# Optimization experiments

Measured on AMD Instinct MI355X. Metric: run time of the kernel, lower is better.

The kernel has to match this reference:

```python
"""One inference step (DEPTH layers) of a hybrid causal decoder: parallel head groups
(Conformer convolution group + RWKV-7 time-mix group) sharing one combined input projection
and one output projection, then cross-attention into 256 memory tokens, then a gated
ConvFFN; every sub-layer is sandwich RMS-normalised.

Inputs
  x_prompt      (BATCH, SEQ, D_MODEL)          new sequences, positions 0..SEQ-1
  x_sample      (DEC_BATCH, DEC_SEQ, D_MODEL)  new tokens at positions PAST_LEN..PAST_LEN+DEC_SEQ-1
  cache_mem_k   (DEPTH, DEC_BATCH, N_MEM, XA_HEADS, XA_HEAD_DIM)  memory keys (contiguous)
  cache_mem_v   (DEPTH, DEC_BATCH, N_MEM, XA_HEADS, XA_HEAD_DIM)  memory values (contiguous)
  state_conv    (DEPTH, DEC_BATCH, CONV_WIDTH-1, C_CONV)          last 30 GLU outputs (conv group)
  state_shift   (DEPTH, DEC_BATCH, N_RWKV_COLS)                   previous token's projected RWKV columns
  state_wkv     (DEPTH, DEC_BATCH, RWKV_HEADS, RWKV_HEAD_DIM, RWKV_HEAD_DIM)  RWKV-7 matrix state [value, key]
  state_ffn     (DEPTH, DEC_BATCH, FFN_CONV_WIDTH-1, 2*D_FF)      last 2 up-projected FFN rows
  mem_prompt    (BATCH, N_MEM, D_MODEL)        memory tokens of the prompt requests
  then per-layer weights with a leading DEPTH axis.

Output tuple
  (y_prompt (BATCH,SEQ,D_MODEL), y_sample (DEC_BATCH,DEC_SEQ,D_MODEL),
   new_conv_prompt (DEPTH,BATCH,CONV_WIDTH-1,C_CONV), new_conv_sample (DEPTH,DEC_BATCH,CONV_WIDTH-1,C_CONV),
   new_shift_prompt (DEPTH,BATCH,N_RWKV_COLS), new_shift_sample (DEPTH,DEC_BATCH,N_RWKV_COLS),
   new_wkv_prompt (DEPTH,BATCH,H,N,N), new_wkv_sample (DEPTH,DEC_BATCH,H,N,N),
   new_ffn_prompt (DEPTH,BATCH,FFN_CONV_WIDTH-1,2*D_FF), new_ffn_sample (DEPTH,DEC_BATCH,FFN_CONV_WIDTH-1,2*D_FF),
   new_mem_k_prompt (DEPTH,BATCH,N_MEM,XA_HEADS,XA_HEAD_DIM), new_mem_v_prompt (same))
"""
import jax, jax.numpy as jnp
from jax import lax

D_MODEL = 2048
BATCH = 4
SEQ = 2048
DEPTH = 1
DEC_BATCH = 128
DEC_SEQ = 8

MIX_WIDTH = D_MODEL
C_CONV = MIX_WIDTH // 2
CONV_WIDTH = 31
RWKV_HEAD_DIM = 64
RWKV_WIDTH = MIX_WIDTH - C_CONV
RWKV_HEADS = RWKV_WIDTH // RWKV_HEAD_DIM
DECAY_LORA = 96
A_LORA = 96
GATE_LORA = 256
N_RWKV_COLS = 3 * RWKV_WIDTH + DECAY_LORA + A_LORA + GATE_LORA
N_IN_COLS = 2 * C_CONV + N_RWKV_COLS
N_MEM = 256
XA_HEADS = 4
XA_HEAD_DIM = D_MODEL // XA_HEADS
D_FF = 11 * D_MODEL // 4
FFN_CONV_WIDTH = 3
RMS_EPS = 1e-6
LN_EPS = 1e-5
GN_EPS = 64e-5


def rms_norm(x, g):
    xf = x.astype(jnp.float32)
    y = xf * lax.rsqrt(jnp.mean(xf * xf, axis=-1, keepdims=True) + RMS_EPS)
    return (y * g.astype(jnp.float32)).astype(x.dtype)


def layer_norm(x, g, b):
    xf = x.astype(jnp.float32)
    mu = jnp.mean(xf, axis=-1, keepdims=True)
    var = jnp.mean(jnp.square(xf - mu), axis=-1, keepdims=True)
    y = (xf - mu) * lax.rsqrt(var + LN_EPS) * g.astype(jnp.float32) + b.astype(jnp.float32)
    return y.astype(x.dtype)


def causal_dwconv(u, past, w, bias):
    k = w.shape[0]
    t = u.shape[1]
    full = jnp.concatenate([past.astype(u.dtype), u], axis=1)
    wf = w.astype(jnp.float32)
    acc = bias.astype(jnp.float32)
    for j in range(k):
        acc = acc + full[:, j:j + t].astype(jnp.float32) * wf[j]
    return acc.astype(u.dtype), full[:, t:]


def wkv_step(S, inp):
    r, w, k, v, a, b = inp
    sa = jnp.einsum('bhij,bhj->bhi', S, a)
    S = S * w[:, :, None, :] + sa[..., None] * b[:, :, None, :] + v[..., None] * k[:, :, None, :]
    y = jnp.einsum('bhij,bhj->bhi', S, r)
    return S, y


def rwkv7_mix(xs, wkv, p):
    f32 = jnp.float32
    b_, t_ = xs.shape[:2]
    W = RWKV_WIDTH
    heads = lambda z: z.reshape(b_, t_, RWKV_HEADS, RWKV_HEAD_DIM)
    r = xs[..., :W].astype(f32)
    k = xs[..., W:2 * W].astype(f32)
    v = xs[..., 2 * W:3 * W].astype(f32)
    o = 3 * W
    wd = xs[..., o:o + DECAY_LORA]
    ad = xs[..., o + DECAY_LORA:o + DECAY_LORA + A_LORA]
    gd = xs[..., o + DECAY_LORA + A_LORA:]
    w_log = -jax.nn.softplus(-(p['w0'] + jnp.tanh(wd) @ p['w_lora']).astype(f32)) - 0.5
    decay = jnp.exp(-jnp.exp(w_log))
    a = jax.nn.sigmoid((p['a0'] + ad @ p['a_lora']).astype(f32))
    g = (jax.nn.sigmoid(gd) @ p['g_lora']).astype(f32)
    kk = heads(k * p['k_k'].astype(f32))
    kk = kk / jnp.maximum(jnp.sqrt(jnp.sum(kk * kk, axis=-1, keepdims=True)), 1e-12)
    k = k * (1.0 + (a - 1.0) * p['k_a'].astype(f32))
    rh, kh, vh, ah = heads(r), heads(k), heads(v), heads(a)
    seq = tuple(jnp.moveaxis(z, 1, 0) for z in (rh, heads(decay), kh, vh, -kk, kk * ah))
    S_new, ys = lax.scan(wkv_step, wkv.astype(f32), seq)
    y = jnp.moveaxis(ys, 0, 1)
    mu = jnp.mean(y, axis=-1, keepdims=True)
    var = jnp.mean(jnp.square(y - mu), axis=-1, keepdims=True)
    yn = ((y - mu) * lax.rsqrt(var + GN_EPS)).reshape(b_, t_, W)
    yn = yn * p['ln_x_g'].astype(f32) + p['ln_x_b'].astype(f32)
    bonus = jnp.sum(rh * kh * heads(jnp.broadcast_to(p['r_k'].astype(f32), r.shape)), axis=-1, keepdims=True) * vh
    out = (yn + bonus.reshape(b_, t_, W)) * g
    return out.astype(xs.dtype), S_new


def memory_kv(mem, p):
    b_ = mem.shape[0]
    m = rms_norm(mem, p['norm_mem'])
    k = (m @ p['w_k']).reshape(b_, N_MEM, XA_HEADS, XA_HEAD_DIM)
    v = (m @ p['w_v']).reshape(b_, N_MEM, XA_HEADS, XA_HEAD_DIM)
    return k, v


def trunk_layer(x, mem_k, mem_v, conv_buf, shift, wkv, ffn_buf, p):
    b_, t_ = x.shape[:2]
    h = rms_norm(x, p['norm_mix_pre'])
    proj = h @ p['w_in']
    glu = proj[..., :C_CONV] * jax.nn.sigmoid(proj[..., C_CONV:2 * C_CONV])
    cv, new_conv = causal_dwconv(glu, conv_buf, p['conv_dw'], p['conv_dw_b'])
    cv = jax.nn.silu(layer_norm(cv, p['conv_ln_g'], p['conv_ln_b']))
    pr = proj[..., 2 * C_CONV:]
    prev = jnp.concatenate([shift[:, None].astype(pr.dtype), pr[:, :-1]], axis=1)
    xs = pr + (prev - pr) * p['rwkv_mu']
    new_shift = pr[:, -1]
    rw, new_wkv = rwkv7_mix(xs, wkv, p)
    mix = jnp.concatenate([cv, rw.astype(cv.dtype)], axis=-1) @ p['w_out']
    x = x + rms_norm(mix, p['norm_mix_post'])
    h = rms_norm(x, p['norm_xa_pre'])
    q = (h @ p['w_q']).reshape(b_, t_, XA_HEADS, XA_HEAD_DIM)
    s = jnp.einsum('bthd,bmhd->bhtm', q, mem_k.astype(q.dtype)).astype(jnp.float32) * (XA_HEAD_DIM ** -0.5)
    attn = jax.nn.softmax(s, axis=-1).astype(x.dtype)
    o = jnp.einsum('bhtm,bmhd->bthd', attn, mem_v.astype(x.dtype)).reshape(b_, t_, XA_HEADS * XA_HEAD_DIM)
    x = x + rms_norm(o @ p['w_o'], p['norm_xa_post'])
    h = rms_norm(x, p['norm_ffn_pre'])
    up = h @ p['w_up']
    uc, new_ffn = causal_dwconv(up, ffn_buf, p['ffn_dw'], p['ffn_dw_b'])
    act = jax.nn.silu(uc[..., :D_FF]) * uc[..., D_FF:]
    x = x + rms_norm(act @ p['w_down'], p['norm_ffn_post'])
    return x, new_conv, new_shift, new_wkv, new_ffn


def setup_inputs(seed: int = 0) -> dict:
    key = jax.random.key(seed)
    ks = iter(jax.random.split(key, 64))
    nrm = lambda shape, s=1.0: jax.random.normal(next(ks), shape, jnp.float32) * s
    gain = lambda n: 1.0 + nrm((DEPTH, n), 0.05)
    L = DEPTH
    return {
        'x_prompt': nrm((BATCH, SEQ, D_MODEL)),
        'x_sample': nrm((DEC_BATCH, DEC_SEQ, D_MODEL)),
        'cache_mem_k': nrm((L, DEC_BATCH, N_MEM, XA_HEADS, XA_HEAD_DIM)),
        'cache_mem_v': nrm((L, DEC_BATCH, N_MEM, XA_HEADS, XA_HEAD_DIM)),
        'state_conv': nrm((L, DEC_BATCH, CONV_WIDTH - 1, C_CONV), 0.5),
        'state_shift': nrm((L, DEC_BATCH, N_RWKV_COLS)),
        'state_wkv': nrm((L, DEC_BATCH, RWKV_HEADS, RWKV_HEAD_DIM, RWKV_HEAD_DIM), 0.1),
        'state_ffn': nrm((L, DEC_BATCH, FFN_CONV_WIDTH - 1, 2 * D_FF)),
        'mem_prompt': nrm((BATCH, N_MEM, D_MODEL)),
        'norm_mix_pre': gain(D_MODEL),
        'w_in': nrm((L, D_MODEL, N_IN_COLS), D_MODEL ** -0.5),
        'conv_dw': nrm((L, CONV_WIDTH, C_CONV), CONV_WIDTH ** -0.5),
        'conv_dw_b': nrm((L, C_CONV), 0.02),
        'conv_ln_g': gain(C_CONV),
        'conv_ln_b': nrm((L, C_CONV), 0.02),
        'rwkv_mu': jax.random.uniform(next(ks), (L, N_RWKV_COLS), jnp.float32),
        'w0': jax.random.uniform(next(ks), (L, RWKV_WIDTH), jnp.float32, -6.0, 1.0),
        'w_lora': nrm((L, DECAY_LORA, RWKV_WIDTH), 0.1 * DECAY_LORA ** -0.5),
        'a0': nrm((L, RWKV_WIDTH), 0.1),
        'a_lora': nrm((L, A_LORA, RWKV_WIDTH), 0.1 * A_LORA ** -0.5),
        'g_lora': nrm((L, GATE_LORA, RWKV_WIDTH), GATE_LORA ** -0.5),
        'k_k': 0.85 + nrm((L, RWKV_WIDTH), 0.05),
        'k_a': 1.0 + nrm((L, RWKV_WIDTH), 0.05),
        'r_k': nrm((L, RWKV_WIDTH), 0.1),
        'ln_x_g': gain(RWKV_WIDTH),
        'ln_x_b': nrm((L, RWKV_WIDTH), 0.02),
        'w_out': nrm((L, MIX_WIDTH, D_MODEL), MIX_WIDTH ** -0.5),
        'norm_mix_post': gain(D_MODEL),
        'norm_xa_pre': gain(D_MODEL),
        'norm_mem': gain(D_MODEL),
        'w_q': nrm((L, D_MODEL, XA_HEADS * XA_HEAD_DIM), D_MODEL ** -0.5),
        'w_k': nrm((L, D_MODEL, XA_HEADS * XA_HEAD_DIM), D_MODEL ** -0.5),
        'w_v': nrm((L, D_MODEL, XA_HEADS * XA_HEAD_DIM), D_MODEL ** -0.5),
        'w_o': nrm((L, XA_HEADS * XA_HEAD_DIM, D_MODEL), (XA_HEADS * XA_HEAD_DIM) ** -0.5),
        'norm_xa_post': gain(D_MODEL),
        'norm_ffn_pre': gain(D_MODEL),
        'w_up': nrm((L, D_MODEL, 2 * D_FF), D_MODEL ** -0.5),
        'ffn_dw': nrm((L, FFN_CONV_WIDTH, 2 * D_FF), FFN_CONV_WIDTH ** -0.5),
        'ffn_dw_b': nrm((L, 2 * D_FF), 0.02),
        'w_down': nrm((L, D_FF, D_MODEL), D_FF ** -0.5),
        'norm_ffn_post': gain(D_MODEL),
    }


def reference(x_prompt, x_sample, cache_mem_k, cache_mem_v, state_conv, state_shift, state_wkv, state_ffn,
              mem_prompt, norm_mix_pre, w_in, conv_dw, conv_dw_b, conv_ln_g, conv_ln_b, rwkv_mu, w0, w_lora,
              a0, a_lora, g_lora, k_k, k_a, r_k, ln_x_g, ln_x_b, w_out, norm_mix_post, norm_xa_pre, norm_mem,
              w_q, w_k, w_v, w_o, norm_xa_post, norm_ffn_pre, w_up, ffn_dw, ffn_dw_b, w_down, norm_ffn_post):
    bp = x_prompt.shape[0]
    dt = x_prompt.dtype
    yp, ys = x_prompt, x_sample
    conv_p, conv_s, shift_p, shift_s, wkv_p, wkv_s, ffn_p, ffn_s, memk_p, memv_p = ([] for _ in range(10))
    for l in range(DEPTH):
        p = {'norm_mix_pre': norm_mix_pre[l], 'w_in': w_in[l], 'conv_dw': conv_dw[l], 'conv_dw_b': conv_dw_b[l],
             'conv_ln_g': conv_ln_g[l], 'conv_ln_b': conv_ln_b[l], 'rwkv_mu': rwkv_mu[l], 'w0': w0[l],
             'w_lora': w_lora[l], 'a0': a0[l], 'a_lora': a_lora[l], 'g_lora': g_lora[l], 'k_k': k_k[l],
             'k_a': k_a[l], 'r_k': r_k[l], 'ln_x_g': ln_x_g[l], 'ln_x_b': ln_x_b[l], 'w_out': w_out[l],
             'norm_mix_post': norm_mix_post[l], 'norm_xa_pre': norm_xa_pre[l], 'norm_mem': norm_mem[l],
             'w_q': w_q[l], 'w_k': w_k[l], 'w_v': w_v[l], 'w_o': w_o[l], 'norm_xa_post': norm_xa_post[l],
             'norm_ffn_pre': norm_ffn_pre[l], 'w_up': w_up[l], 'ffn_dw': ffn_dw[l], 'ffn_dw_b': ffn_dw_b[l],
             'w_down': w_down[l], 'norm_ffn_post': norm_ffn_post[l]}
        mk, mv = memory_kv(mem_prompt, p)
        yp, c1, s1, w1, f1 = trunk_layer(
            yp, mk, mv,
            jnp.zeros((bp, CONV_WIDTH - 1, C_CONV), dt),
            jnp.zeros((bp, N_RWKV_COLS), dt),
            jnp.zeros((bp, RWKV_HEADS, RWKV_HEAD_DIM, RWKV_HEAD_DIM), jnp.float32),
            jnp.zeros((bp, FFN_CONV_WIDTH - 1, 2 * D_FF), dt), p)
        ys, c2, s2, w2, f2 = trunk_layer(ys, cache_mem_k[l], cache_mem_v[l], state_conv[l], state_shift[l],
                                         state_wkv[l], state_ffn[l], p)
        conv_p.append(c1); conv_s.append(c2); shift_p.append(s1); shift_s.append(s2)
        wkv_p.append(w1); wkv_s.append(w2); ffn_p.append(f1); ffn_s.append(f2)
        memk_p.append(mk); memv_p.append(mv)
    return (yp, ys, jnp.stack(conv_p), jnp.stack(conv_s), jnp.stack(shift_p), jnp.stack(shift_s),
            jnp.stack(wkv_p), jnp.stack(wkv_s), jnp.stack(ffn_p), jnp.stack(ffn_s),
            jnp.stack(memk_p), jnp.stack(memv_p))
```

## Files before the change

### kernel.hip

```cpp
#include <hip/hip_runtime.h>
#include <hip/hip_cooperative_groups.h>
#include <cstdio>
#include <cstdint>
namespace cg = cooperative_groups;
constexpr int D = 2048, MP = 8192, MS = 1024, M = MP + MS, SEQ = 2048, TS = 8, NBP = 4, NBS = 128;
constexpr int CC = 1024, CW = 31, RW = 1024, RH = 16, HD = 64;
constexpr int NRC = 3520, NRCP = 3584, NINP = 5632;
constexpr int NMEM = 256, XH = 4, XD = 512, DFF = 5632, DFF2 = 11264;
namespace pg8 {
#define PG8_LAS __attribute__((address_space(3)))
typedef unsigned short bf16_t;
typedef short bf16x8 __attribute__((ext_vector_type(8)));
typedef float f32x4 __attribute__((ext_vector_type(4)));
typedef unsigned u32x4 __attribute__((ext_vector_type(4)));
constexpr int BM = 256, BK = 64, HALF = 128, HTB = HALF * BK * 2  , STAGE_BYTES = 8 * HTB, NXCD = 8, WGM = 8;

__host__ __device__ __forceinline__ int lds_byte(int r, int c) { const int st = (r >> 4) * 2 + (c >> 5), rr = r & 15, cc = c & 31, ob = rr * 64 + cc * 2; return st * 1024 + (ob ^ (((ob >> 9) & 1) << 5)); }
__host__ __device__ __forceinline__ void stage_rc(int b, int& R, int& C) { const int st = b / 1024, sb = b % 1024, swz = sb ^ (((sb >> 9) & 1) << 5); R = (st >> 1) * 16 + swz / 64; C = (st & 1) * 32 + (swz % 64) / 2; }
__host__ __device__ __forceinline__ int perm32(int rho) { const int n = rho >> 4, i = rho & 15; return 8 * (i >> 2) + 4 * n + (i & 3); }

struct Unit { int pm, pn; };
struct Gemm { const bf16_t* A; const bf16_t* Bt; int M, N, K; };

struct StaticOrder {
    int nM, nN, nwg, G, c;
    __host__ __device__ void init(int M, int N, int G_, int c_) { nM = M / BM; nN = N / BM; nwg = nM * nN; G = G_; c = c_; }
    __host__ __device__ bool next(int i, Unit& u) const {
        const long L = (long)i * G + c; if (L >= nwg) return false;
        int wgid = (int)L; { const int q = nwg / NXCD, r = nwg % NXCD, xcd = wgid % NXCD, off = wgid / NXCD; wgid = (xcd < r ? xcd * (q + 1) : r * (q + 1) + (xcd - r) * q) + off; }
        const int nig = WGM * nN, gid = wgid / nig, fm = gid * WGM, gsz = (nM - fm) < WGM ? (nM - fm) : WGM;
        u.pm = fm + ((wgid % nig) % gsz); u.pn = (wgid % nig) / gsz; return true;
    }
    __device__ __forceinline__ void a_ready(const Unit&) const {}
    __device__ __forceinline__ void done(const Unit&) const {}
};

__device__ __forceinline__ unsigned cvt_pk_bf16(float lo, float hi) { unsigned r; asm volatile("v_cvt_pk_bf16_f32 %0, %1, %2" : "=v"(r) : "v"(lo), "v"(hi)); return r; }
typedef float f32x2 __attribute__((ext_vector_type(2)));
typedef unsigned u32x2 __attribute__((ext_vector_type(2)));
struct EpiIn {
    static constexpr bool PERM = true, AFTER_DRAIN = false;
    bf16_t* glu; bf16_t* pr; float* oconv_p; float* oconv_s; float* oshift_p; float* oshift_s;
    __device__ __forceinline__ void operator()(const f32x4 (&acc)[2][2][4][2], const Unit& u, int wr, int wc, int fr, int fq) const {
        const int row0 = u.pm * BM + wr * 64 + fr;
        if (u.pn < 8) {
#pragma unroll
            for (int ai = 0; ai < 2; ++ai)
#pragma unroll
                for (int m = 0; m < 4; ++m) {
                    const int row = row0 + ai * HALF + m * 16;
                    float* cdst = nullptr;
                    if (row < MP) { const int t = row & (SEQ - 1); if (t >= SEQ - 30) cdst = oconv_p + (size_t)((row >> 11) * 30 + (t - (SEQ - 30))) * CC; }
                    else { const int rs = row - MP; cdst = oconv_s + (size_t)((rs >> 3) * 30 + 22 + (rs & 7)) * CC; }
#pragma unroll
                    for (int bj = 0; bj < 2; ++bj) {
                        const int cgl = 16 * (8 * u.pn + 4 * bj + wc) + 4 * fq;
                        const f32x4 a = acc[ai][bj][m][0], g = acc[ai][bj][m][1];
                        f32x4 v;
#pragma unroll
                        for (int e = 0; e < 4; ++e) v[e] = a[e] / (1.0f + __expf(-g[e]));
                        u32x2 w; w.x = cvt_pk_bf16(v[0], v[1]); w.y = cvt_pk_bf16(v[2], v[3]);
                        *(u32x2*)(glu + (size_t)row * CC + cgl) = w;
                        if (cdst) *(f32x4*)(cdst + cgl) = v;
                    }
                }
        } else {
#pragma unroll
            for (int ai = 0; ai < 2; ++ai)
#pragma unroll
                for (int m = 0; m < 4; ++m) {
                    const int row = row0 + ai * HALF + m * 16;
                    float* sdst = nullptr;
                    if (row < MP) { if ((row & (SEQ - 1)) == SEQ - 1) sdst = oshift_p + (size_t)(row >> 11) * NRC; }
                    else { const int rs = row - MP; if ((rs & 7) == 7) sdst = oshift_s + (size_t)(rs >> 3) * NRC; }
#pragma unroll
                    for (int bj = 0; bj < 2; ++bj) {
                        const int jj0 = 256 * (u.pn - 8) + 128 * bj + 32 * wc + 8 * fq;
                        const f32x4 v0 = acc[ai][bj][m][0], v1 = acc[ai][bj][m][1];
                        u32x4 w; w.x = cvt_pk_bf16(v0[0], v0[1]); w.y = cvt_pk_bf16(v0[2], v0[3]); w.z = cvt_pk_bf16(v1[0], v1[1]); w.w = cvt_pk_bf16(v1[2], v1[3]);
                        *(u32x4*)(pr + (size_t)row * NRCP + jj0) = w;
                        if (sdst && jj0 < NRC) { *(f32x4*)(sdst + jj0) = v0; *(f32x4*)(sdst + jj0 + 4) = v1; }
                    }
                }
        }
    }
};
struct EpiKV {
    static constexpr bool PERM = false, AFTER_DRAIN = false;
    float* ok; float* ov; bf16_t* kb; bf16_t* vt;
    __device__ __forceinline__ void operator()(const f32x4 (&acc)[2][2][4][2], const Unit& u, int wr, int wc, int fr, int fq) const {
        const int row0 = u.pm * BM + wr * 64 + fr;
#pragma unroll
        for (int ai = 0; ai < 2; ++ai)
#pragma unroll
            for (int m = 0; m < 4; ++m) {
                const int r = row0 + ai * HALF + m * 16;
#pragma unroll
                for (int bj = 0; bj < 2; ++bj)
#pragma unroll
                    for (int n = 0; n < 2; ++n) {
                        const int c = 256 * u.pn + 128 * bj + 32 * wc + 16 * n + 4 * fq;
                        const f32x4 v = acc[ai][bj][m][n];
                        if (u.pn < 8) {
                            *(f32x4*)(ok + (size_t)r * 2048 + c) = v;
                            u32x2 w; w.x = cvt_pk_bf16(v[0], v[1]); w.y = cvt_pk_bf16(v[2], v[3]);
                            *(u32x2*)(kb + (size_t)r * 2048 + c) = w;
                        } else {
                            const int cv = c - 2048;
                            *(f32x4*)(ov + (size_t)r * 2048 + cv) = v;
                            const int b = r >> 8, key = r & 255, h = cv >> 9, d = cv & 511;
                            bf16_t* dst = vt + ((size_t)((b * 4 + h) * 512 + d)) * 256 + key;
                            const unsigned w0 = cvt_pk_bf16(v[0], v[1]), w1 = cvt_pk_bf16(v[2], v[3]);
                            dst[0] = (bf16_t)(w0 & 0xffffu); dst[256] = (bf16_t)(w0 >> 16); dst[512] = (bf16_t)(w1 & 0xffffu); dst[768] = (bf16_t)(w1 >> 16);
                        }
                    }
            }
    }
};
struct EpiF32 {
    static constexpr bool PERM = false, AFTER_DRAIN = false;
    float* C; int ldc;
    __device__ __forceinline__ void operator()(const f32x4 (&acc)[2][2][4][2], const Unit& u, int wr, int wc, int fr, int fq) const {
        const int row0 = u.pm * BM + wr * 64 + fr, col0 = u.pn * BM + wc * 32 + 4 * fq;
#pragma unroll
        for (int ai = 0; ai < 2; ++ai)
#pragma unroll
            for (int m = 0; m < 4; ++m) { float* rowp = C + (size_t)(row0 + ai * HALF + m * 16) * ldc + col0;
#pragma unroll
                for (int bj = 0; bj < 2; ++bj)
#pragma unroll
                    for (int n = 0; n < 2; ++n) *(f32x4*)(rowp + bj * HALF + n * 16) = acc[ai][bj][m][n]; }
    }
};
struct EpiBf16S {
    static constexpr bool PERM = true, AFTER_DRAIN = false;
    bf16_t* O; int ldc; float scale; float* f;
    __device__ __forceinline__ void operator()(const f32x4 (&acc)[2][2][4][2], const Unit& u, int wr, int wc, int fr, int fq) const {
        const int row0 = u.pm * BM + wr * 64 + fr, col0 = u.pn * BM + wc * 32 + 8 * fq;
#pragma unroll
        for (int ai = 0; ai < 2; ++ai)
#pragma unroll
            for (int m = 0; m < 4; ++m) {
                const int row = row0 + ai * HALF + m * 16;
                long foff = -1;
                if (f) {
                    if (row < MP) { const int t = row & (SEQ - 1); if (t >= SEQ - 2) foff = (long)((row >> 11) * 2 + (t - (SEQ - 2))) * DFF2; }
                    else { const int rs = row - MP, t = rs & 7; if (t >= 6) foff = (long)(NBP * 2 + (rs >> 3) * 2 + (t - 6)) * DFF2; }
                }
                float* fdst = f + (foff < 0 ? 0 : foff);
                bf16_t* rowp = O + (size_t)row * ldc + col0;
#pragma unroll
                for (int bj = 0; bj < 2; ++bj) {
                    const f32x4 v0 = acc[ai][bj][m][0] * scale, v1 = acc[ai][bj][m][1] * scale;
                    u32x4 w; w.x = cvt_pk_bf16(v0[0], v0[1]); w.y = cvt_pk_bf16(v0[2], v0[3]); w.z = cvt_pk_bf16(v1[0], v1[1]); w.w = cvt_pk_bf16(v1[2], v1[3]);
                    *(u32x4*)(rowp + bj * HALF) = w;
                    if (foff >= 0) { *(f32x4*)(fdst + col0 + bj * HALF) = v0; *(f32x4*)(fdst + col0 + bj * HALF + 4) = v1; }
                }
            }
    }
};

template <class Epi, class Sched, bool ALIGN_EPI = false, bool SP2 = false>
__device__ __forceinline__ void gemm_phase(PG8_LAS unsigned char* lds, const Gemm g, const Sched& S, const Epi& E) {
    int tid_ = threadIdx.x; asm volatile("" : "+v"(tid_));
    const int tid = tid_, wid = __builtin_amdgcn_readfirstlane(tid >> 6), lane = tid & 63, wr = wid >> 2, wc = wid & 3, fr = lane & 15, fq = lane >> 4;
    const int K = g.K, nt = K / BK;
    unsigned voffA[2], voffB[2];
#pragma unroll
    for (int i = 0; i < 2; ++i) { int R, C; stage_rc(tid * 16 + i * 8192, R, C); const int Rb = Epi::PERM ? ((R & ~31) + perm32(R & 31)) : R;
        voffA[i] = (unsigned)(R * K + C) * 2u; voffB[i] = (unsigned)(Rb * K + C) * 2u; }
    const size_t kstep = (size_t)(BK * 2);
    const size_t hstep = (size_t)HALF * K * 2;
    const size_t tstep = 2 * hstep;
    const unsigned ldsw = (unsigned)wid * 1024u;
    const int aoff = lds_byte(wr * 64 + fr, fq * 8), boff = lds_byte(wc * 32 + fr, fq * 8);
#define PG8_SA(b, h) (((b) * 2 + (h)) * HTB)
#define PG8_SB(b, h) ((4 + (b) * 2 + (h)) * HTB)
#define PG8_STAGE(bufoff, gbase, voff) do { _Pragma("unroll") for (int _i = 0; _i < 2; ++_i) \
        __builtin_amdgcn_global_load_lds((const unsigned*)((const char*)(gbase) + (voff)[_i]), (PG8_LAS unsigned*)(lds + (bufoff) + ldsw + _i * 8192), 16, 0, 0); } while (0)
#define PG8_LDA(dst, b, h) do { _Pragma("unroll") for (int m = 0; m < 4; ++m) _Pragma("unroll") for (int k = 0; k < 2; ++k) dst[m][k] = *(const PG8_LAS bf16x8*)(lds + PG8_SA(b, h) + aoff + m * 2048 + k * 1024); } while (0)
#define PG8_LDB(dst, b, h) do { _Pragma("unroll") for (int n = 0; n < 2; ++n) _Pragma("unroll") for (int k = 0; k < 2; ++k) dst[n][k] = *(const PG8_LAS bf16x8*)(lds + PG8_SB(b, h) + boff + n * 2048 + k * 1024); } while (0)
#define PG8_MMA(ai, bj, At, Bt) do { __builtin_amdgcn_s_setprio(1); _Pragma("unroll") for (int m = 0; m < 4; ++m) _Pragma("unroll") for (int n = 0; n < 2; ++n) _Pragma("unroll") for (int k = 0; k < 2; ++k) \
        acc[ai][bj][m][n] = __builtin_amdgcn_mfma_f32_16x16x32_bf16(Bt[n][k], At[m][k], acc[ai][bj][m][n], 0, 0, 0); __builtin_amdgcn_s_setprio(0); } while (0)
#define PG8_WAIT_V(n) asm volatile("s_waitcnt vmcnt(" #n ")" ::: "memory")
#define PG8_WAIT_L(n) asm volatile("s_waitcnt lgkmcnt(" #n ")" ::: "memory")
#define PG8_BAR __builtin_amdgcn_s_barrier()
#define PG8_SCHED __builtin_amdgcn_sched_barrier(0)
    Unit cur, nxt; int ui = 0;
    if (!S.next(0, cur)) return;
    f32x4 acc[2][2][4][2];
#pragma unroll
    for (int a = 0; a < 2; ++a)
#pragma unroll
        for (int b = 0; b < 2; ++b)
#pragma unroll
            for (int m = 0; m < 4; ++m)
#pragma unroll
                for (int n = 0; n < 2; ++n) acc[a][b][m][n] = (f32x4){0.f, 0.f, 0.f, 0.f};
    bf16x8 At[4][2], B0[2][2], B1[2][2];
    const char* cA = (const char*)g.A + (size_t)cur.pm * tstep; const char* cB = (const char*)g.Bt + (size_t)cur.pn * tstep;
    S.a_ready(cur);
    if constexpr (SP2) {
        PG8_STAGE(PG8_SB(0, 0), cB, voffB); PG8_STAGE(PG8_SB(0, 1), cB + hstep, voffB); PG8_STAGE(PG8_SA(0, 0), cA, voffA); PG8_STAGE(PG8_SA(0, 1), cA + hstep, voffA);
        if (wr == 1) PG8_BAR;
        PG8_WAIT_V(2); PG8_BAR;
        PG8_STAGE(PG8_SB(1, 0), cB + kstep, voffB); PG8_STAGE(PG8_SA(1, 0), cA + kstep, voffA); PG8_STAGE(PG8_SB(1, 1), cB + hstep + kstep, voffB);
        PG8_WAIT_V(6); PG8_BAR;
    } else {
        PG8_STAGE(PG8_SB(0, 0), cB, voffB); PG8_STAGE(PG8_SA(0, 0), cA, voffA); PG8_STAGE(PG8_SB(0, 1), cB + hstep, voffB); PG8_STAGE(PG8_SA(0, 1), cA + hstep, voffA);
        if (wr == 1) PG8_BAR;
        PG8_WAIT_V(4); PG8_BAR;
        PG8_STAGE(PG8_SB(1, 0), cB + kstep, voffB); PG8_STAGE(PG8_SA(1, 0), cA + kstep, voffA); PG8_STAGE(PG8_SB(1, 1), cB + hstep + kstep, voffB);
        PG8_WAIT_V(6); PG8_BAR;
    }
    for (;;) {
        const bool has_next = S.next(ui + 1, nxt);
        const char* nA = has_next ? (const char*)g.A + (size_t)nxt.pm * tstep : cA; const char* nB = has_next ? (const char*)g.Bt + (size_t)nxt.pn * tstep : cB;
        for (int t = 0; t < nt; t += 2) {
            const bool last = (t == nt - 2);
            const char* a1 = cA + (size_t)(t + 1) * kstep;
            const char* a2 = last ? nA : cA + (size_t)(t + 2) * kstep; const char* b2 = last ? nB : cB + (size_t)(t + 2) * kstep;
            const char* a3 = a2 + kstep; const char* b3 = b2 + kstep;
            if (last && has_next) S.a_ready(nxt);
            if constexpr (SP2) {
            PG8_LDB(B0, 0, 0); PG8_LDB(B1, 0, 1); PG8_SCHED; PG8_LDA(At, 0, 0); PG8_STAGE(PG8_SA(1, 1), a1 + hstep, voffA);
            PG8_WAIT_V(8); PG8_WAIT_L(0); PG8_BAR; PG8_MMA(0, 0, At, B0); PG8_MMA(0, 1, At, B1); PG8_BAR; PG8_SCHED;
            PG8_LDA(At, 0, 1); PG8_STAGE(PG8_SB(0, 0), b2, voffB); PG8_STAGE(PG8_SB(0, 1), b2 + hstep, voffB); PG8_STAGE(PG8_SA(0, 0), a2, voffA);
            PG8_WAIT_V(8); PG8_WAIT_L(0); PG8_BAR; PG8_MMA(1, 0, At, B0); PG8_MMA(1, 1, At, B1); PG8_BAR; PG8_SCHED;
            PG8_LDB(B0, 1, 0); PG8_LDB(B1, 1, 1); PG8_SCHED; PG8_LDA(At, 1, 0); PG8_STAGE(PG8_SA(0, 1), a2 + hstep, voffA);
            PG8_WAIT_V(8); PG8_WAIT_L(0); PG8_BAR; PG8_MMA(0, 0, At, B0); PG8_MMA(0, 1, At, B1); PG8_BAR; PG8_SCHED;
            PG8_LDA(At, 1, 1); PG8_STAGE(PG8_SB(1, 0), b3, voffB); PG8_STAGE(PG8_SB(1, 1), b3 + hstep, voffB); PG8_STAGE(PG8_SA(1, 0), a3, voffA);
            PG8_WAIT_V(8); PG8_WAIT_L(0); PG8_BAR; PG8_MMA(1, 0, At, B0); PG8_MMA(1, 1, At, B1); PG8_BAR; PG8_SCHED;
            } else {
            PG8_LDB(B0, 0, 0); PG8_SCHED; PG8_LDA(At, 0, 0); PG8_STAGE(PG8_SA(1, 1), a1 + hstep, voffA);
            PG8_WAIT_L(8); PG8_BAR; PG8_WAIT_L(0); PG8_MMA(0, 0, At, B0); PG8_BAR; PG8_SCHED;
            PG8_LDB(B1, 0, 1); PG8_STAGE(PG8_SB(0, 0), b2, voffB);
            PG8_BAR; PG8_WAIT_L(0); PG8_MMA(0, 1, At, B1); PG8_BAR;
            PG8_LDA(At, 0, 1); PG8_STAGE(PG8_SA(0, 0), a2, voffA);
            PG8_BAR; PG8_WAIT_L(0); PG8_MMA(1, 0, At, B0); PG8_BAR; PG8_SCHED;
            PG8_STAGE(PG8_SB(0, 1), b2 + hstep, voffB);
            PG8_WAIT_V(6); PG8_BAR; PG8_MMA(1, 1, At, B1); PG8_BAR;
            PG8_LDB(B0, 1, 0); PG8_SCHED; PG8_LDA(At, 1, 0); PG8_STAGE(PG8_SA(0, 1), a2 + hstep, voffA);
            PG8_WAIT_L(8); PG8_BAR; PG8_WAIT_L(0); PG8_MMA(0, 0, At, B0); PG8_BAR; PG8_SCHED;
            PG8_LDB(B1, 1, 1); PG8_STAGE(PG8_SB(1, 0), b3, voffB);
            PG8_BAR; PG8_WAIT_L(0); PG8_MMA(0, 1, At, B1); PG8_BAR;
            PG8_LDA(At, 1, 1); PG8_STAGE(PG8_SA(1, 0), a3, voffA);
            PG8_BAR; PG8_WAIT_L(0); PG8_MMA(1, 0, At, B0); PG8_BAR; PG8_SCHED;
            PG8_STAGE(PG8_SB(1, 1), b3 + hstep, voffB);
            PG8_WAIT_V(6); PG8_BAR; PG8_MMA(1, 1, At, B1); PG8_BAR;
            }
        }
        if constexpr (ALIGN_EPI) { if (wr == 0) PG8_BAR; }
        if constexpr (!Epi::AFTER_DRAIN) { E(acc, cur, wr, wc, fr, fq); S.done(cur); }
        if (!has_next) break;
#pragma unroll
        for (int a = 0; a < 2; ++a)
#pragma unroll
            for (int b = 0; b < 2; ++b)
#pragma unroll
                for (int m = 0; m < 4; ++m)
#pragma unroll
                    for (int n = 0; n < 2; ++n) acc[a][b][m][n] = (f32x4){0.f, 0.f, 0.f, 0.f};
        cur = nxt; cA = nA; cB = nB; ++ui;
        if constexpr (ALIGN_EPI) { if (wr == 1) PG8_BAR; }
    }
    PG8_WAIT_V(0);
    if constexpr (!ALIGN_EPI) { if (wr == 0) PG8_BAR; }
    PG8_BAR;
    if constexpr (Epi::AFTER_DRAIN) { E.fused(acc, cur, wr, wc, fr, fq, lds, wid, lane); S.done(cur); }
#undef PG8_SA
#undef PG8_SB
#undef PG8_STAGE
#undef PG8_LDA
#undef PG8_LDB
#undef PG8_MMA
#undef PG8_WAIT_V
#undef PG8_WAIT_L
#undef PG8_BAR
#undef PG8_SCHED
}
}
#ifndef PG8_SP2
#define PG8_SP2 true
#endif
#ifndef PG8_ALIGN
#define PG8_ALIGN true
#endif
#define LAS __attribute__((address_space(3)))
typedef unsigned short bf16;
typedef unsigned v4u __attribute__((ext_vector_type(4)));
typedef unsigned v2u __attribute__((ext_vector_type(2)));
typedef float f32x4 __attribute__((ext_vector_type(4)));
typedef float f32x2 __attribute__((ext_vector_type(2)));
typedef short bf16x8 __attribute__((ext_vector_type(8)));
constexpr int NT = 512;
constexpr int LDS_BYTES = 147456;
constexpr int NPHASE = 15;

constexpr size_t MiB = 1u << 20;
constexpr size_t WS_WIN = 1 * MiB, WS_WKV = 23 * MiB, WS_WOUT = 39 * MiB, WS_WQ = 47 * MiB, WS_WO = 55 * MiB, WS_WUP = 63 * MiB, WS_WDN = 107 * MiB;
constexpr size_t WS_LW = 129 * MiB, WS_LA = 129 * MiB + 256 * 1024, WS_LG = 129 * MiB + 512 * 1024;
constexpr size_t WS_HB = 130 * MiB, WS_MB = 166 * MiB, WS_A2 = 170 * MiB, WS_MIX = 206 * MiB, WS_X1 = 278 * MiB, WS_Q = 350 * MiB, WS_O = 386 * MiB;
constexpr size_t WS_KB = 422 * MiB, WS_VT = 426 * MiB, WS_Y = 430 * MiB, WS_G = 466 * MiB, WS_BON = 502 * MiB;
constexpr size_t WS_SHB = 818 * MiB;
constexpr size_t WS_SI = 503 * MiB, SB_STRIDE = 18 * MiB;
constexpr size_t WS_SW = WS_SI + 5 * SB_STRIDE;
constexpr size_t WS_UP = 503 * MiB;
constexpr size_t WS_GLU = 719 * MiB, WS_PR = 737 * MiB;
constexpr size_t WS_ACT = 719 * MiB;
constexpr size_t WS_END = 820 * MiB;
constexpr size_t O_YP = 0, O_YS = 16777216, O_CP = 18874368, O_CS = 18997248, O_SP = 22929408, O_SS = 22943488, O_WP = 23394048, O_WS = 23656192,
                 O_FP = 32044800, O_FS = 32134912, O_MK = 35018496, O_MV = 37115648, O_END = 39212800;

enum { I_XP = 0, I_XS, I_CK, I_CV, I_SCONV, I_SSHIFT, I_SWKV, I_SFFN, I_MEM, I_NMIXPRE, I_WIN, I_CDW, I_CDWB, I_CLNG, I_CLNB, I_MU, I_W0, I_WLORA, I_A0, I_ALORA,
       I_GLORA, I_KK, I_KA, I_RK, I_LNXG, I_LNXB, I_WOUT, I_NMIXPOST, I_NXAPRE, I_NMEM, I_WQ, I_WK, I_WV, I_WO, I_NXAPOST, I_NFFNPRE, I_WUP, I_FDW, I_FDWB, I_WDOWN,
       I_NFFNPOST, N_IN };

struct Params { const float* in[N_IN]; float* out; unsigned char* ws; int ph_lo, ph_hi; };

__device__ __forceinline__ unsigned f2bf(float f) { unsigned u = __builtin_bit_cast(unsigned, f); return (u + 0x7fffu + ((u >> 16) & 1u)) >> 16; }
__device__ __forceinline__ unsigned pk2(float lo, float hi) { return f2bf(lo) | (f2bf(hi) << 16); }
__device__ __forceinline__ float bflo(unsigned u) { return __builtin_bit_cast(float, u << 16); }
__device__ __forceinline__ float bfhi(unsigned u) { return __builtin_bit_cast(float, u & 0xffff0000u); }
__device__ __forceinline__ float wave_sum(float v) {
#pragma unroll
    for (int o = 1; o < 64; o <<= 1) v += __shfl_xor(v, o);
    return v;
}
__device__ __forceinline__ float wave_max(float v) {
#pragma unroll
    for (int o = 1; o < 64; o <<= 1) v = fmaxf(v, __shfl_xor(v, o));
    return v;
}
__device__ __forceinline__ float sigm(float x) { return 1.0f / (1.0f + __expf(-x)); }
#define LDS_WAIT() asm volatile("s_waitcnt lgkmcnt(0)" ::: "memory")

typedef __attribute__((address_space(1))) unsigned gu32;
#define XB_TMO      128
#define XB_XCNT(j)  (256  + 64 * (j))
#define XB_XSUB(j)  (1280 + 64 * (j))
#define XB_XGEN(j)  (2304 + 64 * (j))
#define XB_TOP      3328
#define XB_TOPGEN   3392
#define XCD_BAR_WORDS 3456
#define XB_SPIN_CAP (1u << 18)

__device__ __forceinline__ unsigned xb_ld(unsigned* p)              { return __hip_atomic_load(p, __ATOMIC_RELAXED, __HIP_MEMORY_SCOPE_AGENT); }
__device__ __forceinline__ unsigned xb_add(unsigned* p, unsigned v) { return __hip_atomic_fetch_add(p, v, __ATOMIC_RELAXED, __HIP_MEMORY_SCOPE_AGENT); }
__device__ __forceinline__ unsigned xb_xcc_id() { return (unsigned)__builtin_amdgcn_s_getreg((3 << 11) | 20) & 0xFu; }
#define XB_SPIN(cond, bar) do { unsigned _sp = 0; while (cond) { __builtin_amdgcn_s_sleep(1); \
    if ((++_sp & 255u) == 0u) { if (xb_ld(&(bar)[XB_TMO])) break; if (_sp > XB_SPIN_CAP) { atomicAdd(&(bar)[XB_TMO], 1u); break; } } } } while (0)

struct XcdBarrier {
    unsigned* bar; unsigned x;
    volatile LAS unsigned* st;
};

__device__ __forceinline__ XcdBarrier xcd_barrier_post(unsigned* bar, volatile LAS unsigned* st) {
    XcdBarrier b; b.bar = bar; b.x = xb_xcc_id(); b.st = st;
    if (threadIdx.x == 0) (void)xb_add(&bar[XB_XCNT(b.x)], 1u);
    return b;
}
__device__ __forceinline__ void xcd_barrier_complete(unsigned* bar, unsigned x, unsigned& nloc, unsigned& nx) {
    const unsigned G = gridDim.x * gridDim.y * gridDim.z;
    unsigned sum, cnt, mine, sp = 0u;
    for (;;) {
        sum = 0u; cnt = 0u; mine = 0u;
#pragma unroll
        for (unsigned j = 0; j < 16; ++j) { const unsigned c = xb_ld(&bar[XB_XCNT(j)]); sum += c; cnt += (c > 0u) ? 1u : 0u; mine = (j == x) ? c : mine; }
        if (sum == G) break;
        __builtin_amdgcn_s_sleep(1);
        if ((++sp & 255u) == 0u) { if (xb_ld(&bar[XB_TMO])) break; if (sp > XB_SPIN_CAP) { atomicAdd(&bar[XB_TMO], 1u); break; } }
    }
    nloc = mine > 0u ? mine : 1u; nx = cnt > 0u ? cnt : 1u;
}

__device__ __forceinline__ void xcd_barrier(const XcdBarrier& b) {
    asm volatile("s_waitcnt vmcnt(0)" ::: "memory");
    __syncthreads();
    if (threadIdx.x == 0) {
        unsigned* bar = b.bar;
        __builtin_amdgcn_s_waitcnt(0);
        unsigned nloc = b.st[0], nx = b.st[1];
        if (nloc == 0u) { xcd_barrier_complete(bar, b.x, nloc, nx); b.st[0] = nloc; b.st[1] = nx; }
        const unsigned old = xb_add(&bar[XB_XSUB(b.x)], 1u);
        const unsigned gen = old / nloc;
        if (old + 1u == (gen + 1u) * nloc) {
            __builtin_amdgcn_fence(__ATOMIC_RELEASE, "agent");
            asm volatile("s_waitcnt vmcnt(0)" ::: "memory");
            const unsigned og = xb_add(&bar[XB_TOP], 1u);
            const unsigned tg = og / nx;
            if (og + 1u == (tg + 1u) * nx) xb_add(&bar[XB_TOPGEN], 1u);
            else XB_SPIN(xb_ld(&bar[XB_TOPGEN]) == tg, bar);
            __builtin_amdgcn_fence(__ATOMIC_ACQUIRE, "agent");
            xb_add(&bar[XB_XGEN(b.x)], 1u);
            asm volatile("s_waitcnt vmcnt(0)" ::: "memory");
        } else {
            XB_SPIN(xb_ld(&bar[XB_XGEN(b.x)]) == gen, bar);
            __builtin_amdgcn_fence(__ATOMIC_ACQUIRE, "agent");
            asm volatile("s_waitcnt vmcnt(0)" ::: "memory");
        }
    }
    __syncthreads();
}

constexpr int MISC_OFF = LDS_BYTES - 64;
struct Ctx { int tid, lane, wave, bid, G, gw, NGW; };
__device__ __forceinline__ unsigned char* wsbase(const Params& P) { const unsigned long long x = (unsigned long long)P.ws; int lo = __builtin_amdgcn_readfirstlane((int)(unsigned)x), hi = __builtin_amdgcn_readfirstlane((int)(unsigned)(x >> 32));
    asm volatile("" : "+s"(lo), "+s"(hi)); return (unsigned char*)(((unsigned long long)(unsigned)hi << 32) | (unsigned)lo); }
__device__ __forceinline__ const float* inp(const Params& P, int i) { int z; asm volatile("s_mov_b32 %0, 0" : "=s"(z)); return P.in[i + z]; }

#ifndef MK_SUBMASK
#define MK_SUBMASK 0
#endif
#define SUBREP(i) for (int sr_ = 0; sr_ < ((((MK_SUBMASK) >> (i)) & 1) ? 2 : 1); ++sr_)
template <class ColMap>
__device__ __forceinline__ void transpose_item(const float* __restrict__ W, int K, int N, bf16* __restrict__ WT, int kb, int jb, int lane, ColMap cm) {
    const int kr = lane >> 4, l16 = lane & 15, k0 = 64 * kb + 16 * kr, j = 64 * jb + 4 * l16;
    const int sc = cm(j);
    f32x4 v[16];
    if (sc >= 0) {
        const float* src = W + (size_t)k0 * N + sc;
#pragma unroll
        for (int q = 0; q < 16; ++q) v[q] = __builtin_nontemporal_load((const f32x4*)(src + (size_t)q * N));
    } else {
#pragma unroll
        for (int q = 0; q < 16; ++q) v[q] = (f32x4){0.f, 0.f, 0.f, 0.f};
    }
#pragma unroll
    for (int e = 0; e < 4; ++e) {
        bf16* dst = WT + (size_t)(j + e) * K + k0;
        v4u o0, o1;
        o0.x = pk2(v[0][e], v[1][e]); o0.y = pk2(v[2][e], v[3][e]); o0.z = pk2(v[4][e], v[5][e]); o0.w = pk2(v[6][e], v[7][e]);
        o1.x = pk2(v[8][e], v[9][e]); o1.y = pk2(v[10][e], v[11][e]); o1.z = pk2(v[12][e], v[13][e]); o1.w = pk2(v[14][e], v[15][e]);
        *(v4u*)dst = o0; *(v4u*)(dst + 8) = o1;
    }
}
struct MapId { __device__ __forceinline__ int operator()(int j) const { return j; } };
struct MapIn {
    __device__ __forceinline__ int operator()(int j) const {
        if (j < 2048) { const int g = j >> 5, q = (j >> 3) & 3, n = (j >> 2) & 1, e = j & 3; return n * 1024 + 16 * g + 4 * q + e; }
        const int jj = j - 2048; return jj < NRC ? 2048 + jj : -1;
    }
};
__device__ __forceinline__ void rms_row_bf16(const float* __restrict__ xrow, const float* __restrict__ g, bf16* __restrict__ orow, int lane) {
    f32x4 v[8]; float s = 0.f;
#pragma unroll
    for (int j = 0; j < 8; ++j) { v[j] = *(const f32x4*)(xrow + 4 * (lane + 64 * j)); s += (v[j][0] * v[j][0] + v[j][1] * v[j][1]) + (v[j][2] * v[j][2] + v[j][3] * v[j][3]); }
    const float r = rsqrtf(wave_sum(s) * (1.0f / 2048.0f) + 1e-6f);
#pragma unroll
    for (int j = 0; j < 8; ++j) { const f32x4 gg = *(const f32x4*)(g + 4 * (lane + 64 * j));
        v2u o; o.x = pk2(v[j][0] * r * gg[0], v[j][1] * r * gg[1]); o.y = pk2(v[j][2] * r * gg[2], v[j][3] * r * gg[3]);
        *(v2u*)(orow + 4 * (lane + 64 * j)) = o; }
}
__device__ __forceinline__ void p0_prologue(const Params& P, const Ctx& C, LAS unsigned char* lds) {
    unsigned char* ws = wsbase(P);
    constexpr int I_IN = 32 * 88, I_SQ = 32 * 32, I_UP = 32 * 176, I_DN = 88 * 32;
    constexpr int NITEMS = I_IN + 5 * I_SQ + I_UP + I_DN;
    SUBREP(6) for (int it = C.gw; it < NITEMS; it += C.NGW) {
        int r = it;
        if (r < I_IN) { transpose_item(inp(P, I_WIN), 2048, 5568, (bf16*)(ws + WS_WIN), r / 88, r % 88, C.lane, MapIn()); continue; } r -= I_IN;
        if (r < I_SQ) { transpose_item(inp(P, I_WK), 2048, 2048, (bf16*)(ws + WS_WKV), r / 32, r % 32, C.lane, MapId()); continue; } r -= I_SQ;
        if (r < I_SQ) { transpose_item(inp(P, I_WV), 2048, 2048, (bf16*)(ws + WS_WKV) + (size_t)2048 * 2048, r / 32, r % 32, C.lane, MapId()); continue; } r -= I_SQ;
        if (r < I_SQ) { transpose_item(inp(P, I_WOUT), 2048, 2048, (bf16*)(ws + WS_WOUT), r / 32, r % 32, C.lane, MapId()); continue; } r -= I_SQ;
        if (r < I_SQ) { transpose_item(inp(P, I_WQ), 2048, 2048, (bf16*)(ws + WS_WQ), r / 32, r % 32, C.lane, MapId()); continue; } r -= I_SQ;
        if (r < I_SQ) { transpose_item(inp(P, I_WO), 2048, 2048, (bf16*)(ws + WS_WO), r / 32, r % 32, C.lane, MapId()); continue; } r -= I_SQ;
        if (r < I_UP) { transpose_item(inp(P, I_WUP), 2048, 11264, (bf16*)(ws + WS_WUP), r / 176, r % 176, C.lane, MapId()); continue; } r -= I_UP;
        transpose_item(inp(P, I_WDOWN), 5632, 2048, (bf16*)(ws + WS_WDN), r / 32, r % 32, C.lane, MapId());
    }
    const int gt = C.bid * NT + C.tid, ngt = C.G * NT;
    { bf16* d = (bf16*)(ws + WS_LW); const float* s = inp(P, I_WLORA); for (int i = gt; i < 1024 * 96; i += ngt) { const int n = i / 96, k = i - n * 96; d[i] = (bf16)f2bf(s[k * 1024 + n]); } }
    { bf16* d = (bf16*)(ws + WS_LA); const float* s = inp(P, I_ALORA); for (int i = gt; i < 1024 * 96; i += ngt) { const int n = i / 96, k = i - n * 96; d[i] = (bf16)f2bf(s[k * 1024 + n]); } }
    { bf16* d = (bf16*)(ws + WS_LG); const float* s = inp(P, I_GLORA); for (int i = gt; i < 1024 * 256; i += ngt) { const int n = i >> 8, k = i & 255; d[i] = (bf16)f2bf(s[k * 1024 + n]); } }
    SUBREP(7) for (int m = C.gw; m < M + 1024; m += C.NGW) {
        if (m < M) { const float* xr = m < MP ? inp(P, I_XP) + (size_t)m * D : inp(P, I_XS) + (size_t)(m - MP) * D; rms_row_bf16(xr, inp(P, I_NMIXPRE), (bf16*)(ws + WS_HB) + (size_t)m * D, C.lane); }
        else { const int r = m - M; rms_row_bf16(inp(P, I_MEM) + (size_t)r * D, inp(P, I_NMEM), (bf16*)(ws + WS_MB) + (size_t)r * D, C.lane); }
    }
    { bf16* d = (bf16*)(ws + WS_SHB); const float* sp = inp(P, I_SSHIFT);
      for (int i = gt; i < (NBS + 1) * NRCP; i += ngt) { const int b = i / NRCP, c = i - b * NRCP; d[i] = (b < NBS && c < NRC) ? (bf16)f2bf(sp[(size_t)b * NRC + c]) : (bf16)0; } }
    { const f32x4* s = (const f32x4*)inp(P, I_SCONV); f32x4* d = (f32x4*)(P.out + O_CS);
      for (int i = gt; i < NBS * 22 * 256; i += ngt) { const int b = i / (22 * 256), r = i - b * (22 * 256); d[(size_t)b * 30 * 256 + r] = s[(size_t)b * 30 * 256 + 8 * 256 + r]; } }
}

template <int R>
__device__ __forceinline__ void conv_task(const Params& P, const Ctx& C, LAS unsigned char* lds, int grow0  , int t0  , int sb  ) {
    unsigned char* ws = wsbase(P);
    const bf16* glu = (const bf16*)(ws + WS_GLU);
    LAS unsigned* st = (LAS unsigned*)lds;
    LAS float* red = (LAS float*)(lds + 98304);
    constexpr int NR = R + 30;
    const float* sconv = inp(P, I_SCONV); const float* cdw = inp(P, I_CDW);
    for (int p = C.tid; p < NR * 128; p += NT) {
        const int rr = p >> 7, ch = p & 127; const int t = t0 - 30 + rr;
        v4u v = (v4u){0u, 0u, 0u, 0u};
        if (t >= 0) v = *(const v4u*)(glu + (size_t)(grow0 - 30 + rr) * CC + ch * 8);
        else if (sb >= 0) { const float* s = sconv + ((size_t)sb * 30 + rr) * CC + ch * 8;
            const f32x4 a = *(const f32x4*)s, b = *(const f32x4*)(s + 4); v.x = pk2(a[0], a[1]); v.y = pk2(a[2], a[3]); v.z = pk2(b[0], b[1]); v.w = pk2(b[2], b[3]); }
        *(LAS v4u*)(st + rr * 512 + ch * 4) = v;
    }
    const int c = 2 * C.tid;
    f32x2 w[31];
#pragma unroll
    for (int j = 0; j < 31; ++j) w[j] = *(const f32x2*)(cdw + j * CC + c);
    const f32x2 bias = *(const f32x2*)(inp(P, I_CDWB) + c);
    f32x2 acc[R];
#pragma unroll
    for (int r = 0; r < R; ++r) acc[r] = bias;
    __syncthreads();
#pragma unroll
    for (int rr = 0; rr < NR; ++rr) {
        if ((rr & 3) == 0) asm volatile("" ::: "memory");
        const unsigned u = st[rr * 512 + C.tid]; const float x0 = bflo(u), x1 = bfhi(u);
#pragma unroll
        for (int r = 0; r < R; ++r) { const int j = rr - r; if (j >= 0 && j < 31) { acc[r][0] += x0 * w[j][0]; acc[r][1] += x1 * w[j][1]; } }
    }
    float s[R];
#pragma unroll
    for (int r = 0; r < R; ++r) s[r] = wave_sum(acc[r][0] + acc[r][1]);
    if (C.lane == 0) {
#pragma unroll
        for (int r = 0; r < R; ++r) red[C.wave * 16 + r] = s[r]; }
    __syncthreads();
    float mean[R];
#pragma unroll
    for (int r = 0; r < R; ++r) { float t = 0.f;
#pragma unroll
        for (int wv = 0; wv < 8; ++wv) t += red[wv * 16 + r];
        mean[r] = t * (1.0f / 1024.0f); }
    __syncthreads();
#pragma unroll
    for (int r = 0; r < R; ++r) { const float d0 = acc[r][0] - mean[r], d1 = acc[r][1] - mean[r]; acc[r][0] = d0; acc[r][1] = d1; s[r] = wave_sum(d0 * d0 + d1 * d1); }
    if (C.lane == 0) {
#pragma unroll
        for (int r = 0; r < R; ++r) red[C.wave * 16 + r] = s[r]; }
    __syncthreads();
    const f32x2 lg = *(const f32x2*)(inp(P, I_CLNG) + c), lb = *(const f32x2*)(inp(P, I_CLNB) + c);
    bf16* a2 = (bf16*)(ws + WS_A2);
#pragma unroll
    for (int r = 0; r < R; ++r) { float t = 0.f;
#pragma unroll
        for (int wv = 0; wv < 8; ++wv) t += red[wv * 16 + r];
        const float rstd = rsqrtf(t * (1.0f / 1024.0f) + 1e-5f);
        float y0 = acc[r][0] * rstd * lg[0] + lb[0], y1 = acc[r][1] * rstd * lg[1] + lb[1];
        y0 = y0 * sigm(y0); y1 = y1 * sigm(y1);
        *(unsigned*)(a2 + (size_t)(grow0 + r) * D + c) = pk2(y0, y1); }
    __syncthreads();
}

#define XS8(cp_, pp_, mp_, off_, xs_) do { const v4u cu_ = *(const v4u*)((cp_) + (off_)); const v4u pu_ = *(const v4u*)((pp_) + (off_)); \
        const f32x4 m0_ = *(const f32x4*)((mp_) + (off_)), m1_ = *(const f32x4*)((mp_) + (off_) + 4); float c_, p_; \
        c_ = bflo(cu_.x); p_ = bflo(pu_.x); xs_[0] = c_ + (p_ - c_) * m0_[0]; c_ = bfhi(cu_.x); p_ = bfhi(pu_.x); xs_[1] = c_ + (p_ - c_) * m0_[1]; \
        c_ = bflo(cu_.y); p_ = bflo(pu_.y); xs_[2] = c_ + (p_ - c_) * m0_[2]; c_ = bfhi(cu_.y); p_ = bfhi(pu_.y); xs_[3] = c_ + (p_ - c_) * m0_[3]; \
        c_ = bflo(cu_.z); p_ = bflo(pu_.z); xs_[4] = c_ + (p_ - c_) * m1_[0]; c_ = bfhi(cu_.z); p_ = bfhi(pu_.z); xs_[5] = c_ + (p_ - c_) * m1_[1]; \
        c_ = bflo(cu_.w); p_ = bflo(pu_.w); xs_[6] = c_ + (p_ - c_) * m1_[2]; c_ = bfhi(cu_.w); p_ = bfhi(pu_.w); xs_[7] = c_ + (p_ - c_) * m1_[3]; } while (0)
#define XS4(cp_, pp_, mp_, off_, xs_) do { const v2u cu_ = *(const v2u*)((cp_) + (off_)); const v2u pu_ = *(const v2u*)((pp_) + (off_)); const f32x4 m0_ = *(const f32x4*)((mp_) + (off_)); float c_, p_; \
        c_ = bflo(cu_.x); p_ = bflo(pu_.x); xs_[0] = c_ + (p_ - c_) * m0_[0]; c_ = bfhi(cu_.x); p_ = bfhi(pu_.x); xs_[1] = c_ + (p_ - c_) * m0_[1]; \
        c_ = bflo(cu_.y); p_ = bflo(pu_.y); xs_[2] = c_ + (p_ - c_) * m0_[2]; c_ = bfhi(cu_.y); p_ = bfhi(pu_.y); xs_[3] = c_ + (p_ - c_) * m0_[3]; } while (0)
__device__ __forceinline__ bf16x8 pack8(const float (&x)[8]) {
    v4u o; o.x = pk2(x[0], x[1]); o.y = pk2(x[2], x[3]); o.z = pk2(x[4], x[5]); o.w = pk2(x[6], x[7]);
    return __builtin_bit_cast(bf16x8, o);
}
__device__ __forceinline__ float tanh_fast(float x) { return 1.0f - 2.0f / (1.0f + __expf(2.0f * x)); }
constexpr int PBUF = 57344;
template <int NH>
__device__ __forceinline__ void prep_task(const Params& P, const Ctx& C, LAS unsigned char* lds, int rowblock, int hbase) {
    const int lane = C.lane, fr = lane & 15, fq = lane >> 4, row = rowblock * 128 + C.wave * 16 + fr;
    unsigned char* ws = wsbase(P);
    const bf16* curp = (const bf16*)(ws + WS_PR) + (size_t)row * NRCP;
    const bf16* prvp = curp - NRCP;
    if (row < MP) { if ((row & (SEQ - 1)) == 0) prvp = (const bf16*)(ws + WS_SHB) + (size_t)NBS * NRCP; }
    else { const int rs = row - MP; if ((rs & 7) == 0) prvp = (const bf16*)(ws + WS_SHB) + (size_t)(rs >> 3) * NRCP; }
    const float* mup = inp(P, I_MU); const float* pkk = inp(P, I_KK); const float* pa0 = inp(P, I_A0); const float* pw0 = inp(P, I_W0); const float* pka = inp(P, I_KA); const float* prk = inp(P, I_RK);
    const bf16* gw = (const bf16*)(ws + WS_LW); const bf16* ga = (const bf16*)(ws + WS_LA); const bf16* gg = (const bf16*)(ws + WS_LG);
#define PREP_STAGE(h_, b_) do { int ll = lane; asm volatile("" : "+v"(ll)); _Pragma("unroll") for (int q = 0; q < 7; ++q) { const int i = C.wave + 8 * q; const int pi = 64 * i + ll; const bf16* src; \
        if (i < 12) src = gw + (size_t)(h_) * 6144 + pi * 8; else if (i < 24) src = ga + (size_t)(h_) * 6144 + (pi - 768) * 8; \
        else { const int p2_ = pi - 1536, r = p2_ >> 5, c = (p2_ & 31) ^ (r & 15); src = gg + (size_t)(h_) * 16384 + r * 256 + c * 8; } \
        __builtin_amdgcn_global_load_lds((const unsigned*)src, (LAS unsigned*)(lds + (b_) * PBUF + i * 1024), 16, 0, 0); } } while (0)
    PREP_STAGE(hbase, 0);
    bf16x8 Aw[3], Aa[3], Ag[8];
    {   const bf16* c8 = curp + 3072 + 8 * fq; const bf16* p8 = prvp + 3072 + 8 * fq; const float* m8 = mup + 3072 + 8 * fq;
#pragma unroll
        for (int s = 0; s < 3; ++s) { float xs[8]; XS8(c8, p8, m8, 32 * s, xs);
#pragma unroll
            for (int e = 0; e < 8; ++e) xs[e] = tanh_fast(xs[e]);
            Aw[s] = pack8(xs); }
#pragma unroll
        for (int s = 0; s < 3; ++s) { float xs[8]; XS8(c8, p8, m8, 96 + 32 * s, xs); Aa[s] = pack8(xs); }
        asm volatile("" ::: "memory");
#pragma unroll
        for (int s = 0; s < 8; ++s) { if (s == 4) asm volatile("" ::: "memory");
            float xs[8]; XS8(c8, p8, m8, 192 + 32 * s, xs);
#pragma unroll
            for (int e = 0; e < 8; ++e) xs[e] = sigm(xs[e]);
            Ag[s] = pack8(xs); }
        asm volatile("" ::: "memory");
    }
    asm volatile("s_waitcnt vmcnt(0)" ::: "memory");
    __syncthreads();
    constexpr size_t SS = SB_STRIDE / 2;
    const f32x4 z4 = (f32x4){0.f, 0.f, 0.f, 0.f};
    const int c00 = hbase * 64 + 4 * fq;
    const bf16* c4 = curp + c00; const bf16* p4 = prvp + c00; const float* m4 = mup + c00;
    const float* qkk = pkk + c00; const float* qa0 = pa0 + c00; const float* qw0 = pw0 + c00; const float* qka = pka + c00; const float* qrk = prk + c00;
    bf16* sb = (bf16*)(ws + WS_SI) + (size_t)row * RW + c00; float* sw = (float*)(ws + WS_SW) + (size_t)row * RW + c00; bf16* gb = (bf16*)(ws + WS_G) + (size_t)row * RW + c00;
    float* bonp = (float*)(ws + WS_BON) + (size_t)row * RH + hbase;
    const int lwo = fr * 192 + fq * 16, lgo = 24576 + fr * 512;
#pragma unroll 1
    for (int hh = 0; hh < NH; ++hh) {
        if (hh + 1 < NH) PREP_STAGE(hbase + hh + 1, (hh + 1) & 1);
        const LAS unsigned char* wb = lds + (hh & 1) * PBUF;
        float ss = 0.f;
#pragma unroll
        for (int nt = 0; nt < 4; ++nt) {
            float xk0[4]; XS4(c4, p4, m4, 1024 + 16 * nt, xk0);
            const f32x4 kkw = *(const f32x4*)(qkk + 16 * nt);
#pragma unroll
            for (int e = 0; e < 4; ++e) { const float t = xk0[e] * kkw[e]; ss += t * t; }
        }
        ss += __shfl_xor(ss, 16); ss += __shfl_xor(ss, 32);
        const float inv = 1.0f / fmaxf(sqrtf(ss), 1e-12f);
        float bon = 0.f;
#pragma unroll
        for (int nt = 0; nt < 4; ++nt) {
            asm volatile("" ::: "memory");
            f32x4 accW = z4, accA = z4, accG = z4;
#pragma unroll
            for (int s = 0; s < 3; ++s) { const bf16x8 bw = *(const LAS bf16x8*)(wb + lwo + nt * 3072 + s * 64), ba = *(const LAS bf16x8*)(wb + 12288 + lwo + nt * 3072 + s * 64);
                accW = __builtin_amdgcn_mfma_f32_16x16x32_bf16(bw, Aw[s], accW, 0, 0, 0); accA = __builtin_amdgcn_mfma_f32_16x16x32_bf16(ba, Aa[s], accA, 0, 0, 0); }
#pragma unroll
            for (int s = 0; s < 8; ++s) { const bf16x8 bg = *(const LAS bf16x8*)(wb + lgo + nt * 8192 + (((4 * s + fq) ^ fr) * 16)); accG = __builtin_amdgcn_mfma_f32_16x16x32_bf16(bg, Ag[s], accG, 0, 0, 0); }
            float xr[4], xv[4], xkk[4];
            XS4(c4, p4, m4, 16 * nt, xr); XS4(c4, p4, m4, 1024 + 16 * nt, xkk); XS4(c4 + 2048, p4 + 2048, m4 + 2048, 16 * nt, xv);
            const f32x4 w0 = *(const f32x4*)(qw0 + 16 * nt), ka = *(const f32x4*)(qka + 16 * nt), rk = *(const f32x4*)(qrk + 16 * nt);
            const f32x4 kkw = *(const f32x4*)(qkk + 16 * nt), a0 = *(const f32x4*)(qa0 + 16 * nt);
            f32x4 vw; float vk[4], va[4], vb[4];
#pragma unroll
            for (int e = 0; e < 4; ++e) {
                const float ee = 0.6065306597126334f * sigm(w0[e] + accW[e]);
                vw[e] = __expf(-ee);
                const float a = sigm(a0[e] + accA[e]);
                const float kn = xkk[e] * kkw[e] * inv;
                const float k2 = xkk[e] * (1.0f + (a - 1.0f) * ka[e]);
                vk[e] = k2; va[e] = -kn; vb[e] = kn * a;
                bon += xr[e] * k2 * rk[e];
            }
            bf16* so = sb + 16 * nt;
            *(v2u*)(so + 0 * SS) = (v2u){pk2(xr[0], xr[1]), pk2(xr[2], xr[3])};
            *(v2u*)(so + 1 * SS) = (v2u){pk2(vk[0], vk[1]), pk2(vk[2], vk[3])};
            *(v2u*)(so + 2 * SS) = (v2u){pk2(xv[0], xv[1]), pk2(xv[2], xv[3])};
            *(v2u*)(so + 3 * SS) = (v2u){pk2(va[0], va[1]), pk2(va[2], va[3])};
            *(v2u*)(so + 4 * SS) = (v2u){pk2(vb[0], vb[1]), pk2(vb[2], vb[3])};
            *(f32x4*)(sw + 16 * nt) = vw;
            *(v2u*)(gb + 16 * nt) = (v2u){pk2(accG[0], accG[1]), pk2(accG[2], accG[3])};
        }
        bon += __shfl_xor(bon, 16); bon += __shfl_xor(bon, 32);
        if (fq == 0) bonp[hh] = bon;
        c4 += 64; p4 += 64; m4 += 64; qkk += 64; qa0 += 64; qw0 += 64; qka += 64; qrk += 64; sb += 64; sw += 64; gb += 64;
        asm volatile("s_waitcnt vmcnt(0)" ::: "memory");
        __syncthreads();
    }
#undef PREP_STAGE
}

constexpr int TC = 32, STEPF = 5 * 64 + 16, STEPQ = STEPF / 4, CHUNKQ = TC * STEPQ;
template <int CTRL> __device__ __forceinline__ float dppf(float x) { return __builtin_bit_cast(float, __builtin_amdgcn_update_dpp(0, __builtin_bit_cast(int, x), CTRL, 0xF, 0xF, true)); }
__device__ __forceinline__ float allred16(float x) {
    x += dppf<0xB1>(x);
    x += dppf<0x4E>(x);
    x += dppf<0x141>(x);
    x += dppf<0x140>(x);
    return x;
}
#define SCAN_BAR() do { asm volatile("s_waitcnt lgkmcnt(0)" ::: "memory"); __builtin_amdgcn_s_barrier(); asm volatile("" ::: "memory"); } while (0)
#define SCAN_STEP(S01, S23, r4, w4, k4, a4, b4, v, yout) do { \
        f32x2 p2 = S01 * (f32x2){a4[0], a4[1]}; p2 = S23 * (f32x2){a4[2], a4[3]} + p2; \
        const float sa = allred16(p2[0] + p2[1]); const f32x2 sa2 = (f32x2){sa, sa}, v2 = (f32x2){v, v}; \
        f32x2 t01 = v2 * (f32x2){k4[0], k4[1]}, t23 = v2 * (f32x2){k4[2], k4[3]}; \
        t01 = sa2 * (f32x2){b4[0], b4[1]} + t01; t23 = sa2 * (f32x2){b4[2], b4[3]} + t23; \
        S01 = S01 * (f32x2){w4[0], w4[1]} + t01; S23 = S23 * (f32x2){w4[2], w4[3]} + t23; \
        f32x2 q2 = S01 * (f32x2){r4[0], r4[1]}; q2 = S23 * (f32x2){r4[2], r4[3]} + q2; \
        yout = allred16(q2[0] + q2[1]); } while (0)
__device__ __forceinline__ void scan_prompt(const Params& P, const Ctx& C, LAS unsigned char* lds, int chain, int rb) {
    unsigned char* ws = wsbase(P);
    const int b = chain >> 4, h = chain & 15, m0 = b * SEQ;
    LAS float* buf = (LAS float*)lds;
    constexpr int NCH = SEQ / TC;
    if (C.wave >= 4) {
        const int ht = C.tid - 256;
        const bf16* SB = (const bf16*)(ws + WS_SI); constexpr size_t SBS = SB_STRIDE / 2; const float* SW = (const float*)(ws + WS_SW);
        v4u stg[7];
#define SCAN_HLOAD(ck_) do { int htl = ht; asm volatile("" : "+v"(htl)); _Pragma("unroll") for (int q = 0; q < 7; ++q) { const int ip = htl + q * 256; if (ip < TC * 50) { const int t = ip / 50, p = ip - t * 50; \
            const size_t rowo = (size_t)(m0 + (ck_) * TC + t) * RW + h * 64; const void* src; \
            if (p < 32) { const int g = p >> 3; const int arr = g == 0 ? 0 : g == 1 ? 1 : g == 2 ? 3 : 4; src = SB + arr * SBS + rowo + 8 * (p & 7); } \
            else if (p < 34) src = SB + 2 * SBS + rowo + rb * 16 + 8 * (p - 32); \
            else src = SW + rowo + 4 * (p - 34); \
            stg[q] = *(const v4u*)src; } } } while (0)
#define SCAN_HWRITE(ck_) do { int htl = ht; asm volatile("" : "+v"(htl)); LAS float* dbase = buf + ((ck_) & 1) * (TC * STEPF); _Pragma("unroll") for (int q = 0; q < 7; ++q) { const int ip = htl + q * 256; if (ip < TC * 50) { const int t = ip / 50, p = ip - t * 50; \
            LAS float* d = dbase + t * STEPF; \
            if (p >= 34) *(LAS v4u*)(d + 64 + 4 * (p - 34)) = stg[q]; \
            else { const int g = p >> 3; const int off = p < 32 ? (g == 0 ? 0 : g == 1 ? 128 : g == 2 ? 192 : 256) + 8 * (p & 7) : 320 + 8 * (p - 32); \
                const v4u u = stg[q]; \
                *(LAS v4u*)(d + off) = (v4u){u.x << 16, u.x & 0xffff0000u, u.y << 16, u.y & 0xffff0000u}; \
                *(LAS v4u*)(d + off + 4) = (v4u){u.z << 16, u.z & 0xffff0000u, u.w << 16, u.w & 0xffff0000u}; } } } } while (0)
        SCAN_HLOAD(0); SCAN_HWRITE(0); SCAN_HLOAD(1);
        SCAN_BAR();
        for (int ck = 0; ck < NCH; ++ck) {
            if (ck + 1 < NCH) SCAN_HWRITE(ck + 1);
            if (ck + 2 < NCH) SCAN_HLOAD(ck + 2);
            SCAN_BAR();
        }
#undef SCAN_HLOAD
#undef SCAN_HWRITE
    } else {
        float* Y = (float*)(ws + WS_Y);
        const int rowl = C.lane >> 4, cl = C.lane & 15, irow = rb * 16 + C.wave * 4 + rowl;
        f32x2 S01 = (f32x2){0.f, 0.f}, S23 = (f32x2){0.f, 0.f};
        float yk = 0.f;
        SCAN_BAR();
        for (int ck = 0; ck < NCH; ++ck) {
            const LAS float* cb = buf + (ck & 1) * (TC * STEPF);
            f32x4 r4 = *(const LAS f32x4*)(cb + 0 * 64 + 4 * cl), w4 = *(const LAS f32x4*)(cb + 1 * 64 + 4 * cl), k4 = *(const LAS f32x4*)(cb + 2 * 64 + 4 * cl);
            f32x4 a4 = *(const LAS f32x4*)(cb + 3 * 64 + 4 * cl), b4 = *(const LAS f32x4*)(cb + 4 * 64 + 4 * cl); float v = cb[320 + C.wave * 4 + rowl];
#pragma unroll 4
            for (int t = 0; t < TC; ++t) {
                const LAS float* nb = cb + (t + 1 < TC ? t + 1 : t) * STEPF;
                const f32x4 nr = *(const LAS f32x4*)(nb + 0 * 64 + 4 * cl), nw = *(const LAS f32x4*)(nb + 1 * 64 + 4 * cl), nk = *(const LAS f32x4*)(nb + 2 * 64 + 4 * cl);
                const f32x4 na = *(const LAS f32x4*)(nb + 3 * 64 + 4 * cl), nbb = *(const LAS f32x4*)(nb + 4 * 64 + 4 * cl); const float nv = nb[320 + C.wave * 4 + rowl];
                float y; SCAN_STEP(S01, S23, r4, w4, k4, a4, b4, v, y);
                yk = (cl == (t & 15)) ? y : yk;
                if ((t & 15) == 15) Y[(size_t)(m0 + ck * TC + (t & ~15) + cl) * RW + h * 64 + irow] = yk;
                r4 = nr; w4 = nw; k4 = nk; a4 = na; b4 = nbb; v = nv;
            }
            SCAN_BAR();
        }
        float* so = P.out + O_WP + ((size_t)chain * 64 + irow) * 64 + 4 * cl;
        *(f32x4*)so = (f32x4){S01[0], S01[1], S23[0], S23[1]};
    }
    __syncthreads();
}
__device__ __forceinline__ f32x4 ld_bf4(const bf16* p) { const v2u u = *(const v2u*)p; return (f32x4){bflo(u.x), bfhi(u.x), bflo(u.y), bfhi(u.y)}; }
__device__ __forceinline__ void scan_sample(const Params& P, const Ctx& C, const float* swkv, int chain, int half) {
    unsigned char* ws = wsbase(P);
    const int b = chain >> 4, h = chain & 15, m0 = MP + 8 * b;
    const bf16* ub = (const bf16*)(ws + WS_SI) + (size_t)m0 * RW + h * 64; constexpr size_t SBS = SB_STRIDE / 2;
    const float* uw = (const float*)(ws + WS_SW) + (size_t)m0 * RW + h * 64;
    float* Y = (float*)(ws + WS_Y);
    const int rowl = C.lane >> 4, cl = C.lane & 15, irow = half * 32 + C.wave * 4 + rowl, lo = 4 * cl;
    const f32x4 s4 = *(const f32x4*)(swkv + ((size_t)chain * 64 + irow) * 64 + 4 * cl);
    f32x2 S01 = (f32x2){s4[0], s4[1]}, S23 = (f32x2){s4[2], s4[3]};
    float yk = 0.f;
#pragma unroll 2
    for (int t = 0; t < 8; ++t) {
        const bf16* ut = ub + t * RW;
        const f32x4 r4 = ld_bf4(ut + 0 * SBS + lo), k4 = ld_bf4(ut + 1 * SBS + lo), a4 = ld_bf4(ut + 3 * SBS + lo), b4 = ld_bf4(ut + 4 * SBS + lo);
        const f32x4 w4 = *(const f32x4*)(uw + t * RW + lo); const float v = bflo((unsigned)(ut + 2 * SBS)[irow]);
        float y; SCAN_STEP(S01, S23, r4, w4, k4, a4, b4, v, y);
        yk = (cl == t) ? y : yk;
    }
    if (cl < 8) Y[(size_t)(m0 + cl) * RW + h * 64 + irow] = yk;
    *(f32x4*)(P.out + O_WS + ((size_t)chain * 64 + irow) * 64 + 4 * cl) = (f32x4){S01[0], S01[1], S23[0], S23[1]};
}

__device__ __forceinline__ void post_row(const Params& P, int row, int lane) {
    unsigned char* ws = wsbase(P);
    const float* Y = (const float*)(ws + WS_Y) + (size_t)row * RW + 16 * lane;
    const bf16* V = (const bf16*)(ws + WS_SI) + 2 * (SB_STRIDE / 2) + (size_t)row * RW + 16 * lane;
    const bf16* G = (const bf16*)(ws + WS_G) + (size_t)row * RW + 16 * lane;
    const float bon = ((const float*)(ws + WS_BON))[(size_t)row * RH + (lane >> 2)];
    float y[16], s = 0.f;
#pragma unroll
    for (int q = 0; q < 4; ++q) { const f32x4 t = *(const f32x4*)(Y + 4 * q); y[4 * q] = t[0]; y[4 * q + 1] = t[1]; y[4 * q + 2] = t[2]; y[4 * q + 3] = t[3]; s += (t[0] + t[1]) + (t[2] + t[3]); }
    s += __shfl_xor(s, 1); s += __shfl_xor(s, 2);
    const float mu = s * (1.0f / 64.0f); float q2 = 0.f;
#pragma unroll
    for (int e = 0; e < 16; ++e) { y[e] -= mu; q2 += y[e] * y[e]; }
    q2 += __shfl_xor(q2, 1); q2 += __shfl_xor(q2, 2);
    const float rstd = rsqrtf(q2 * (1.0f / 64.0f) + 64e-5f);
    const float* lg = inp(P, I_LNXG) + 16 * lane; const float* lb = inp(P, I_LNXB) + 16 * lane;
    unsigned o[8];
#pragma unroll
    for (int q = 0; q < 4; ++q) { const f32x4 g4 = *(const f32x4*)(lg + 4 * q), b4 = *(const f32x4*)(lb + 4 * q), v4 = ld_bf4(V + 4 * q), gg = ld_bf4(G + 4 * q);
        float r[4];
#pragma unroll
        for (int e = 0; e < 4; ++e) r[e] = (y[4 * q + e] * rstd * g4[e] + b4[e] + bon * v4[e]) * gg[e];
        o[2 * q] = pk2(r[0], r[1]); o[2 * q + 1] = pk2(r[2], r[3]); }
    bf16* dst = (bf16*)(ws + WS_A2) + (size_t)row * D + 1024 + 16 * lane;
    *(v4u*)dst = (v4u){o[0], o[1], o[2], o[3]}; *(v4u*)(dst + 8) = (v4u){o[4], o[5], o[6], o[7]};
}

__device__ __forceinline__ void rowpass(const float* xa, const float* __restrict__ mix, const float* __restrict__ g1, float* xo,
                                        const float* __restrict__ g2, bf16* __restrict__ hb, int lane) {
    f32x4 mv[8]; float s = 0.f;
#pragma unroll
    for (int j = 0; j < 8; ++j) { mv[j] = *(const f32x4*)(mix + 4 * (lane + 64 * j)); s += (mv[j][0] * mv[j][0] + mv[j][1] * mv[j][1]) + (mv[j][2] * mv[j][2] + mv[j][3] * mv[j][3]); }
    const float r = rsqrtf(wave_sum(s) * (1.0f / 2048.0f) + 1e-6f);
    float s2 = 0.f;
#pragma unroll
    for (int j = 0; j < 8; ++j) { const f32x4 a = *(const f32x4*)(xa + 4 * (lane + 64 * j)), gg = *(const f32x4*)(g1 + 4 * (lane + 64 * j));
        mv[j] = a + mv[j] * r * gg; *(f32x4*)(xo + 4 * (lane + 64 * j)) = mv[j];
        s2 += (mv[j][0] * mv[j][0] + mv[j][1] * mv[j][1]) + (mv[j][2] * mv[j][2] + mv[j][3] * mv[j][3]); }
    if (hb) {
        const float r2 = rsqrtf(wave_sum(s2) * (1.0f / 2048.0f) + 1e-6f);
#pragma unroll
        for (int j = 0; j < 8; ++j) { const f32x4 gg = *(const f32x4*)(g2 + 4 * (lane + 64 * j));
            v2u o; o.x = pk2(mv[j][0] * r2 * gg[0], mv[j][1] * r2 * gg[1]); o.y = pk2(mv[j][2] * r2 * gg[2], mv[j][3] * r2 * gg[3]);
            *(v2u*)(hb + 4 * (lane + 64 * j)) = o; }
    }
}
__device__ __forceinline__ void attn_prompt_task(const Params& P, const Ctx& C, LAS unsigned char* lds, int b, int h, int qt) {
    unsigned char* ws = wsbase(P);
    const bf16* Qg = (const bf16*)(ws + WS_Q); const bf16* Kg = (const bf16*)(ws + WS_KB); const bf16* VTg = (const bf16*)(ws + WS_VT);
    bf16* Og = (bf16*)(ws + WS_O);
    const int fr = C.lane & 15, fq = C.lane >> 4;
    const int qrow = b * SEQ + qt * 128 + C.wave * 16 + fr;
    constexpr int BUFB = 33792;
    bf16x8 Qf[16];
#pragma unroll
    for (int s = 0; s < 16; ++s) Qf[s] = *(const bf16x8*)(Qg + (size_t)qrow * D + h * XD + 32 * s + 8 * fq);
    f32x4 accS[16];
#pragma unroll
    for (int nt = 0; nt < 16; ++nt) accS[nt] = (f32x4){0.f, 0.f, 0.f, 0.f};
    v4u stg[4];
#define ATT_GLOAD(c_) do { if ((c_) < 8) { _Pragma("unroll") for (int i = 0; i < 4; ++i) { const int idx = C.tid + i * NT, key = idx >> 3, ch = idx & 7; \
            stg[i] = *(const v4u*)(Kg + (size_t)(b * NMEM + key) * D + h * XD + (c_) * 64 + ch * 8); } } \
        else { _Pragma("unroll") for (int i = 0; i < 4; ++i) { const int idx = C.tid + i * NT, dd = idx >> 5, ch = idx & 31; \
            stg[i] = *(const v4u*)(VTg + ((size_t)((b * XH + h) * XD + ((c_) - 8) * 64 + dd)) * NMEM + ch * 8); } } } while (0)
#define ATT_SWRITE(c_) do { LAS unsigned char* sbuf = lds + ((c_) & 1) * BUFB; if ((c_) < 8) { _Pragma("unroll") for (int i = 0; i < 4; ++i) { const int idx = C.tid + i * NT, key = idx >> 3, ch = idx & 7; \
            *(LAS v4u*)(sbuf + key * 128 + ((ch ^ (key & 7)) * 16)) = stg[i]; } } \
        else { _Pragma("unroll") for (int i = 0; i < 4; ++i) { const int idx = C.tid + i * NT, dd = idx >> 5, ch = idx & 31; \
            *(LAS v4u*)(sbuf + dd * 528 + ch * 16) = stg[i]; } } } while (0)
    ATT_GLOAD(0); ATT_SWRITE(0); __syncthreads();
    bf16x8 Pf[8];
#pragma unroll
    for (int c = 0; c < 8; ++c) {
        ATT_GLOAD(c + 1);
        const LAS unsigned char* sbuf = lds + (c & 1) * BUFB;
#pragma unroll
        for (int ss = 0; ss < 2; ++ss)
#pragma unroll
            for (int nt = 0; nt < 16; ++nt) {
                const int key = 16 * nt + fr, ch = ss * 4 + fq;
                const bf16x8 kf = *(const LAS bf16x8*)(sbuf + key * 128 + ((ch ^ (key & 7)) * 16));
                accS[nt] = __builtin_amdgcn_mfma_f32_16x16x32_bf16(kf, Qf[2 * c + ss], accS[nt], 0, 0, 0);
            }
        if (c == 7) {
            float mx = -3.0e38f;
#pragma unroll
            for (int nt = 0; nt < 16; ++nt) mx = fmaxf(mx, fmaxf(fmaxf(accS[nt][0], accS[nt][1]), fmaxf(accS[nt][2], accS[nt][3])));
            mx = fmaxf(mx, __shfl_xor(mx, 16)); mx = fmaxf(mx, __shfl_xor(mx, 32));
            float sum = 0.f;
#pragma unroll
            for (int nt = 0; nt < 16; ++nt) {
#pragma unroll
                for (int e = 0; e < 4; ++e) { const float p = exp2f(accS[nt][e] - mx); accS[nt][e] = p; sum += p; } }
            sum += __shfl_xor(sum, 16); sum += __shfl_xor(sum, 32);
            const float inv = 1.0f / sum;
#pragma unroll
            for (int s = 0; s < 8; ++s) { v4u o; o.x = pk2(accS[2 * s][0] * inv, accS[2 * s][1] * inv); o.y = pk2(accS[2 * s][2] * inv, accS[2 * s][3] * inv);
                o.z = pk2(accS[2 * s + 1][0] * inv, accS[2 * s + 1][1] * inv); o.w = pk2(accS[2 * s + 1][2] * inv, accS[2 * s + 1][3] * inv); Pf[s] = __builtin_bit_cast(bf16x8, o); }
        }
        ATT_SWRITE(c + 1);
        __syncthreads();
    }
    for (int c = 8; c < 16; ++c) {
        if (c + 1 < 16) ATT_GLOAD(c + 1);
        const LAS unsigned char* sbuf = lds + (c & 1) * BUFB;
        const int dv = c - 8;
        f32x4 accO[4];
#pragma unroll
        for (int nd = 0; nd < 4; ++nd) accO[nd] = (f32x4){0.f, 0.f, 0.f, 0.f};
#pragma unroll
        for (int s = 0; s < 8; ++s)
#pragma unroll
            for (int nd = 0; nd < 4; ++nd) {
                const LAS unsigned char* rp = sbuf + (nd * 16 + fr) * 528 + (32 * s + 4 * fq) * 2;
                const v2u lo = *(const LAS v2u*)rp, hi = *(const LAS v2u*)(rp + 32);
                const bf16x8 vf = __builtin_bit_cast(bf16x8, ((v4u){lo.x, lo.y, hi.x, hi.y}));
                accO[nd] = __builtin_amdgcn_mfma_f32_16x16x32_bf16(vf, Pf[s], accO[nd], 0, 0, 0);
            }
#pragma unroll
        for (int nd = 0; nd < 4; ++nd) { v2u o; o.x = pk2(accO[nd][0], accO[nd][1]); o.y = pk2(accO[nd][2], accO[nd][3]);
            *(v2u*)(Og + (size_t)qrow * D + h * XD + dv * 64 + nd * 16 + 4 * fq) = o; }
        if (c + 1 < 16) ATT_SWRITE(c + 1);
        __syncthreads();
    }
#undef ATT_GLOAD
#undef ATT_SWRITE
}
__device__ __forceinline__ void attn_sample_task(const Params& P, const Ctx& C, LAS unsigned char* lds, int b, int h) {
    unsigned char* ws = wsbase(P);
    const bf16* Qg = (const bf16*)(ws + WS_Q); bf16* Og = (bf16*)(ws + WS_O);
    const float* CK = inp(P, I_CK); const float* CV = inp(P, I_CV);
    LAS float* sS = (LAS float*)lds;
    LAS float* sP = (LAS float*)(lds + 8192);
    const int row0 = MP + 8 * b;
    float qv[8][8];
#pragma unroll
    for (int q = 0; q < 8; ++q) { const bf16* qp = Qg + (size_t)(row0 + q) * D + h * XD;
        const v2u a = *(const v2u*)(qp + 4 * C.lane), c2 = *(const v2u*)(qp + 256 + 4 * C.lane);
        qv[q][0] = bflo(a.x); qv[q][1] = bfhi(a.x); qv[q][2] = bflo(a.y); qv[q][3] = bfhi(a.y); qv[q][4] = bflo(c2.x); qv[q][5] = bfhi(c2.x); qv[q][6] = bflo(c2.y); qv[q][7] = bfhi(c2.y); }
    for (int k0 = 0; k0 < 32; k0 += 4) {
        f32x4 ka[4], kb2[4];
#pragma unroll
        for (int u = 0; u < 4; ++u) { const float* kp = CK + ((size_t)(b * NMEM + C.wave * 32 + k0 + u) * XH + h) * XD; ka[u] = *(const f32x4*)(kp + 4 * C.lane); kb2[u] = *(const f32x4*)(kp + 256 + 4 * C.lane); }
#pragma unroll
        for (int u = 0; u < 4; ++u) {
            float part[8];
#pragma unroll
            for (int q = 0; q < 8; ++q) part[q] = (qv[q][0] * ka[u][0] + qv[q][1] * ka[u][1]) + (qv[q][2] * ka[u][2] + qv[q][3] * ka[u][3]) + (qv[q][4] * kb2[u][0] + qv[q][5] * kb2[u][1]) + (qv[q][6] * kb2[u][2] + qv[q][7] * kb2[u][3]);
#pragma unroll
            for (int q = 0; q < 8; ++q) part[q] = wave_sum(part[q]);
            if (C.lane == 0) {
#pragma unroll
                for (int q = 0; q < 8; ++q) sS[q * 256 + C.wave * 32 + k0 + u] = part[q]; }
        }
    }
    __syncthreads();
    {
        const int q = C.wave; const f32x4 s4 = *(const LAS f32x4*)(sS + q * 256 + 4 * C.lane);
        const float mx = wave_max(fmaxf(fmaxf(s4[0], s4[1]), fmaxf(s4[2], s4[3])));
        const float p0 = exp2f(s4[0] - mx), p1 = exp2f(s4[1] - mx), p2 = exp2f(s4[2] - mx), p3 = exp2f(s4[3] - mx);
        const float inv = 1.0f / wave_sum((p0 + p1) + (p2 + p3));
        sP[(4 * C.lane + 0) * 8 + q] = p0 * inv; sP[(4 * C.lane + 1) * 8 + q] = p1 * inv; sP[(4 * C.lane + 2) * 8 + q] = p2 * inv; sP[(4 * C.lane + 3) * 8 + q] = p3 * inv;
    }
    __syncthreads();
    float acc[8];
#pragma unroll
    for (int q = 0; q < 8; ++q) acc[q] = 0.f;
    const int d = C.wave * 64 + C.lane;
    for (int k0 = 0; k0 < 256; k0 += 8) {
        float vv[8];
#pragma unroll
        for (int u = 0; u < 8; ++u) vv[u] = CV[((size_t)(b * NMEM + k0 + u) * XH + h) * XD + d];
#pragma unroll
        for (int u = 0; u < 8; ++u) { const f32x4 pa = *(const LAS f32x4*)(sP + (k0 + u) * 8), pb = *(const LAS f32x4*)(sP + (k0 + u) * 8 + 4);
            acc[0] += pa[0] * vv[u]; acc[1] += pa[1] * vv[u]; acc[2] += pa[2] * vv[u]; acc[3] += pa[3] * vv[u];
            acc[4] += pb[0] * vv[u]; acc[5] += pb[1] * vv[u]; acc[6] += pb[2] * vv[u]; acc[7] += pb[3] * vv[u]; }
    }
#pragma unroll
    for (int q = 0; q < 8; ++q) Og[(size_t)(row0 + q) * D + h * XD + d] = (bf16)f2bf(acc[q]);
    __syncthreads();
}

__device__ __forceinline__ void unpack8(const v4u u, float (&x)[8]) { x[0] = bflo(u.x); x[1] = bfhi(u.x); x[2] = bflo(u.y); x[3] = bfhi(u.y); x[4] = bflo(u.z); x[5] = bfhi(u.z); x[6] = bflo(u.w); x[7] = bfhi(u.w); }
__device__ __forceinline__ void ffn_conv_act(const Params& P, const Ctx& C) {
    unsigned char* ws = wsbase(P);
    const bf16* UP = (const bf16*)(ws + WS_UP); bf16* ACT = (bf16*)(ws + WS_ACT);
    const float* FW = inp(P, I_FDW); const float* FB = inp(P, I_FDWB); const float* SF = inp(P, I_SFFN);
    constexpr int NG = DFF / 8;
    constexpr int NRUN = 256 + 128;
    for (int it = C.bid * NT + C.tid; it < NRUN * NG; it += C.G * NT) {
        const int run = it / NG, c = (it - run * NG) * 8;
        int row0, nrow, sb = -1, t0;
        if (run < 256) { row0 = run * 32; nrow = 32; t0 = row0 & (SEQ - 1); } else { sb = run - 256; row0 = MP + 8 * sb; nrow = 8; t0 = 0; }
        float w[2][3][8], bs[2][8];
#pragma unroll
        for (int hf = 0; hf < 2; ++hf) {
#pragma unroll
            for (int j = 0; j < 3; ++j) { const f32x4 a = *(const f32x4*)(FW + j * DFF2 + hf * DFF + c), b2 = *(const f32x4*)(FW + j * DFF2 + hf * DFF + c + 4);
                w[hf][j][0] = a[0]; w[hf][j][1] = a[1]; w[hf][j][2] = a[2]; w[hf][j][3] = a[3]; w[hf][j][4] = b2[0]; w[hf][j][5] = b2[1]; w[hf][j][6] = b2[2]; w[hf][j][7] = b2[3]; }
            const f32x4 a = *(const f32x4*)(FB + hf * DFF + c), b2 = *(const f32x4*)(FB + hf * DFF + c + 4);
            bs[hf][0] = a[0]; bs[hf][1] = a[1]; bs[hf][2] = a[2]; bs[hf][3] = a[3]; bs[hf][4] = b2[0]; bs[hf][5] = b2[1]; bs[hf][6] = b2[2]; bs[hf][7] = b2[3];
        }
        float xm2[2][8], xm1[2][8];
#pragma unroll
        for (int hf = 0; hf < 2; ++hf) {
            if (sb >= 0) { const float* s = SF + (size_t)sb * 2 * DFF2 + hf * DFF + c;
                const f32x4 a = *(const f32x4*)s, b2 = *(const f32x4*)(s + 4), a1 = *(const f32x4*)(s + DFF2), b1 = *(const f32x4*)(s + DFF2 + 4);
                xm2[hf][0] = a[0]; xm2[hf][1] = a[1]; xm2[hf][2] = a[2]; xm2[hf][3] = a[3]; xm2[hf][4] = b2[0]; xm2[hf][5] = b2[1]; xm2[hf][6] = b2[2]; xm2[hf][7] = b2[3];
                xm1[hf][0] = a1[0]; xm1[hf][1] = a1[1]; xm1[hf][2] = a1[2]; xm1[hf][3] = a1[3]; xm1[hf][4] = b1[0]; xm1[hf][5] = b1[1]; xm1[hf][6] = b1[2]; xm1[hf][7] = b1[3]; }
            else if (t0 > 0) { unpack8(*(const v4u*)(UP + (size_t)(row0 - 2) * DFF2 + hf * DFF + c), xm2[hf]); unpack8(*(const v4u*)(UP + (size_t)(row0 - 1) * DFF2 + hf * DFF + c), xm1[hf]); }
            else {
#pragma unroll
                for (int e = 0; e < 8; ++e) { xm2[hf][e] = 0.f; xm1[hf][e] = 0.f; } }
        }
        for (int r0 = 0; r0 < nrow; r0 += 4) {
            v4u u[4][2];
#pragma unroll
            for (int i = 0; i < 4; ++i) { u[i][0] = *(const v4u*)(UP + (size_t)(row0 + r0 + i) * DFF2 + c); u[i][1] = *(const v4u*)(UP + (size_t)(row0 + r0 + i) * DFF2 + DFF + c); }
#pragma unroll
            for (int i = 0; i < 4; ++i) {
                float x[2][8], uc[2][8];
                unpack8(u[i][0], x[0]); unpack8(u[i][1], x[1]);
#pragma unroll
                for (int hf = 0; hf < 2; ++hf)
#pragma unroll
                    for (int e = 0; e < 8; ++e) { uc[hf][e] = bs[hf][e] + w[hf][0][e] * xm2[hf][e] + w[hf][1][e] * xm1[hf][e] + w[hf][2][e] * x[hf][e]; xm2[hf][e] = xm1[hf][e]; xm1[hf][e] = x[hf][e]; }
                float a[8];
#pragma unroll
                for (int e = 0; e < 8; ++e) a[e] = uc[0][e] * sigm(uc[0][e]) * uc[1][e];
                v4u o; o.x = pk2(a[0], a[1]); o.y = pk2(a[2], a[3]); o.z = pk2(a[4], a[5]); o.w = pk2(a[6], a[7]);
                *(v4u*)(ACT + (size_t)(row0 + r0 + i) * DFF + c) = o;
            }
        }
    }
}

template <bool COOP>
__global__ void __launch_bounds__(NT, 2) mega(Params P) {
    extern __shared__ __attribute__((aligned(16))) unsigned char lds_raw[];
    LAS unsigned char* lds = (LAS unsigned char*)lds_raw;
    Ctx C0; C0.tid = threadIdx.x; C0.lane = C0.tid & 63; C0.wave = __builtin_amdgcn_readfirstlane(C0.tid >> 6); C0.bid = blockIdx.x; C0.G = gridDim.x;
    C0.gw = C0.bid * 8 + C0.wave; C0.NGW = C0.G * 8;
    const int lo = P.ph_lo, hi = P.ph_hi;
    if (threadIdx.x < 4) ((LAS unsigned*)(lds + MISC_OFF))[threadIdx.x] = 0u;
    __syncthreads();
    XcdBarrier xbar; xbar.bar = nullptr; xbar.x = 0; xbar.st = nullptr;
    if constexpr (COOP) xbar = xcd_barrier_post((unsigned*)P.ws, (volatile LAS unsigned*)(lds + MISC_OFF));
#ifndef MK_ONLY
#define MK_ONLY -1
#endif
#define IN(k) ((MK_ONLY < 0 || MK_ONLY == (k)) && lo <= (k) && (k) < hi)
#define PH_CTX() Ctx C = C0; unsigned char* ws = wsbase(P); (void)ws; asm volatile("" : "+v"(C.tid), "+v"(C.lane), "+s"(C.wave), "+s"(C.gw), "+s"(C.bid))
#ifndef MK_REPMASK
#define MK_REPMASK 0
#endif
#define NREP(k) (((MK_REPMASK >> (k)) & 1) ? 2 : 1)
#define SEAM(k) do { if constexpr (COOP) { if (IN(k) && IN((k) + 1)) { if ((k) == 0) cg::this_grid().sync(); else xcd_barrier(xbar); } } } while (0)

    for (int rep_ = 0; rep_ < NREP(0); ++rep_) if (IN(0)) { PH_CTX(); p0_prologue(P, C, lds); __syncthreads(); }
    SEAM(0);
    for (int rep_ = 0; rep_ < NREP(1); ++rep_) if (IN(1)) { PH_CTX();
        { pg8::Gemm g{(const pg8::bf16_t*)(ws + WS_HB), (const pg8::bf16_t*)(ws + WS_WIN), M, NINP, D}; pg8::StaticOrder S; S.init(M, NINP, C.G, C.bid);
          pg8::EpiIn E{(pg8::bf16_t*)(ws + WS_GLU), (pg8::bf16_t*)(ws + WS_PR), P.out + O_CP, P.out + O_CS, P.out + O_SP, P.out + O_SS};
          pg8::gemm_phase<pg8::EpiIn, pg8::StaticOrder, PG8_ALIGN, PG8_SP2>(lds, g, S, E); }
        { pg8::Gemm g{(const pg8::bf16_t*)(ws + WS_MB), (const pg8::bf16_t*)(ws + WS_WKV), 1024, 4096, D}; pg8::StaticOrder S; S.init(1024, 4096, C.G, (C.bid + C.G - 24) % C.G);
          pg8::EpiKV E{P.out + O_MK, P.out + O_MV, (pg8::bf16_t*)(ws + WS_KB), (pg8::bf16_t*)(ws + WS_VT)};
          pg8::gemm_phase<pg8::EpiKV, pg8::StaticOrder, PG8_ALIGN, PG8_SP2>(lds, g, S, E); }
    }
    SEAM(1);
    for (int rep_ = 0; rep_ < NREP(2); ++rep_) if (IN(2)) { PH_CTX();
        SUBREP(0) for (int tk = C.bid; tk < 640; tk += C.G) {
            if (tk < 512) { const int b = tk >> 7, r0 = (tk & 127) * 16; conv_task<16>(P, C, lds, b * SEQ + r0, r0, -1); }
            else { const int sb = tk - 512; conv_task<8>(P, C, lds, MP + 8 * sb, 0, sb); }
        }
        SUBREP(1) for (int tk = C.bid; tk < 144; tk += C.G) prep_task<8>(P, C, lds, tk >> 1, (tk & 1) * 8);
    }
    SEAM(2);
    for (int rep_ = 0; rep_ < NREP(3); ++rep_) if (IN(3)) { PH_CTX();
        const float* swkv = inp(P, I_SWKV);
        SUBREP(2) for (int tk = C.bid; tk < 256; tk += C.G) scan_prompt(P, C, lds, tk >> 2, tk & 3);
        SUBREP(3) for (int tk = C.bid; tk < 4096; tk += C.G) scan_sample(P, C, swkv, tk >> 1, tk & 1);
    }
    SEAM(3);
    for (int rep_ = 0; rep_ < NREP(4); ++rep_) if (IN(4)) { PH_CTX(); for (int m = C.gw; m < M; m += C.NGW) post_row(P, m, C.lane); }
    SEAM(4);
    for (int rep_ = 0; rep_ < NREP(5); ++rep_) if (IN(5)) { PH_CTX(); pg8::Gemm g{(const pg8::bf16_t*)(ws + WS_A2), (const pg8::bf16_t*)(ws + WS_WOUT), M, D, D}; pg8::StaticOrder S; S.init(M, D, C.G, C.bid);
        pg8::EpiF32 E{(float*)(ws + WS_MIX), D}; pg8::gemm_phase<pg8::EpiF32, pg8::StaticOrder, PG8_ALIGN, PG8_SP2>(lds, g, S, E); }
    SEAM(5);
    for (int rep_ = 0; rep_ < NREP(6); ++rep_) if (IN(6)) { PH_CTX(); const float* xp = inp(P, I_XP); const float* xs = inp(P, I_XS); const float* g1 = inp(P, I_NMIXPOST); const float* g2 = inp(P, I_NXAPRE);
        for (int m = C.gw; m < M; m += C.NGW) { const float* xr = m < MP ? xp + (size_t)m * D : xs + (size_t)(m - MP) * D;
        rowpass(xr, (const float*)(ws + WS_MIX) + (size_t)m * D, g1, (float*)(ws + WS_X1) + (size_t)m * D, g2, (bf16*)(ws + WS_HB) + (size_t)m * D, C.lane); } }
    SEAM(6);
    for (int rep_ = 0; rep_ < NREP(7); ++rep_) if (IN(7)) { PH_CTX(); pg8::Gemm g{(const pg8::bf16_t*)(ws + WS_HB), (const pg8::bf16_t*)(ws + WS_WQ), M, D, D}; pg8::StaticOrder S; S.init(M, D, C.G, C.bid);
        pg8::EpiBf16S E{(pg8::bf16_t*)(ws + WS_Q), D, 0.06375871479f  , nullptr};
        pg8::gemm_phase<pg8::EpiBf16S, pg8::StaticOrder, PG8_ALIGN, PG8_SP2>(lds, g, S, E); }
    SEAM(7);
    for (int rep_ = 0; rep_ < NREP(8); ++rep_) if (IN(8)) { PH_CTX();
        SUBREP(4) for (int tk = C.bid; tk < 256; tk += C.G) attn_prompt_task(P, C, lds, tk >> 6, (tk >> 4) & 3, tk & 15);
        SUBREP(5) for (int tk = C.bid; tk < 512; tk += C.G) attn_sample_task(P, C, lds, tk >> 2, tk & 3);
    }
    SEAM(8);
    for (int rep_ = 0; rep_ < NREP(9); ++rep_) if (IN(9)) { PH_CTX(); pg8::Gemm g{(const pg8::bf16_t*)(ws + WS_O), (const pg8::bf16_t*)(ws + WS_WO), M, D, D}; pg8::StaticOrder S; S.init(M, D, C.G, C.bid);
        pg8::EpiF32 E{(float*)(ws + WS_MIX), D}; pg8::gemm_phase<pg8::EpiF32, pg8::StaticOrder, PG8_ALIGN, PG8_SP2>(lds, g, S, E); }
    SEAM(9);
    for (int rep_ = 0; rep_ < NREP(10); ++rep_) if (IN(10)) { PH_CTX(); const float* g1 = inp(P, I_NXAPOST); const float* g2 = inp(P, I_NFFNPRE);
        for (int m = C.gw; m < M; m += C.NGW) { float* x1 = (float*)(ws + WS_X1) + (size_t)m * D;
        rowpass(x1, (const float*)(ws + WS_MIX) + (size_t)m * D, g1, x1, g2, (bf16*)(ws + WS_HB) + (size_t)m * D, C.lane); } }
    SEAM(10);
    for (int rep_ = 0; rep_ < NREP(11); ++rep_) if (IN(11)) { PH_CTX(); pg8::Gemm g{(const pg8::bf16_t*)(ws + WS_HB), (const pg8::bf16_t*)(ws + WS_WUP), M, DFF2, D}; pg8::StaticOrder S; S.init(M, DFF2, C.G, C.bid);
        pg8::EpiBf16S E{(pg8::bf16_t*)(ws + WS_UP), DFF2, 1.0f, P.out + O_FP};
        pg8::gemm_phase<pg8::EpiBf16S, pg8::StaticOrder, PG8_ALIGN, PG8_SP2>(lds, g, S, E); }
    SEAM(11);
    for (int rep_ = 0; rep_ < NREP(12); ++rep_) if (IN(12)) { PH_CTX(); ffn_conv_act(P, C); }
    SEAM(12);
    for (int rep_ = 0; rep_ < NREP(13); ++rep_) if (IN(13)) { PH_CTX(); pg8::Gemm g{(const pg8::bf16_t*)(ws + WS_ACT), (const pg8::bf16_t*)(ws + WS_WDN), M, D, DFF}; pg8::StaticOrder S; S.init(M, D, C.G, C.bid);
        pg8::EpiF32 E{(float*)(ws + WS_MIX), D}; pg8::gemm_phase<pg8::EpiF32, pg8::StaticOrder, PG8_ALIGN, PG8_SP2>(lds, g, S, E); }
    SEAM(13);
    for (int rep_ = 0; rep_ < NREP(14); ++rep_) if (IN(14)) { PH_CTX(); const float* g1 = inp(P, I_NFFNPOST);
        for (int m = C.gw; m < M; m += C.NGW) { const float* x2 = (const float*)(ws + WS_X1) + (size_t)m * D;
        float* yo = m < MP ? P.out + O_YP + (size_t)m * D : P.out + O_YS + (size_t)(m - MP) * D;
        rowpass(x2, (const float*)(ws + WS_MIX) + (size_t)m * D, g1, yo, nullptr, nullptr, C.lane); } }
#undef IN
#undef SEAM
}

#ifndef MK_ONE_LAUNCH
#define MK_ONE_LAUNCH 1
#endif
extern "C" void kernel_launch(void* const* d_in, const int* in_sizes, int n_in, void* d_out, int out_size, void* d_ws, size_t ws_size, hipStream_t stream) {
    static int grid = 0;
    if (grid == 0) {
        if (n_in != N_IN || (size_t)out_size != O_END || ws_size < WS_END) { fprintf(stderr, "kernel_launch: unexpected sizes: n_in %d out %d ws %zu (need %zu)\n", n_in, out_size, ws_size, (size_t)WS_END); grid = -1; return; }
        int dev = 0, cus = 0, per_cu = 0;
        (void)hipGetDevice(&dev); (void)hipDeviceGetAttribute(&cus, hipDeviceAttributeMultiprocessorCount, dev);
        (void)hipFuncSetAttribute((const void*)mega<(MK_ONE_LAUNCH != 0)>, hipFuncAttributeMaxDynamicSharedMemorySize, LDS_BYTES);
        (void)hipOccupancyMaxActiveBlocksPerMultiprocessor(&per_cu, (const void*)mega<(MK_ONE_LAUNCH != 0)>, NT, LDS_BYTES);
        fprintf(stderr, "kernel_launch: cus %d, occupancy query %d block(s)/CU, ws %zu MiB\n", cus, per_cu, ws_size >> 20);
        (void)hipGetLastError();
        grid = cus;
        if (per_cu < 1) { fprintf(stderr, "kernel_launch: occupancy query says 0 blocks per CU\n"); }
    }
    if (grid < 0) return;
    if (hipMemsetAsync(d_ws, 0, 16384, stream) != hipSuccess) { fprintf(stderr, "kernel_launch: hipMemsetAsync failed\n"); return; }
    Params p{};
    for (int i = 0; i < N_IN; ++i) p.in[i] = (const float*)d_in[i];
    p.out = (float*)d_out; p.ws = (unsigned char*)d_ws;
#if MK_ONE_LAUNCH
    p.ph_lo = 0; p.ph_hi = NPHASE;
    void* args[] = {&p};
    hipError_t e = hipLaunchCooperativeKernel((const void*)mega<true>, dim3(grid), dim3(NT), args, LDS_BYTES, stream);
    if (e != hipSuccess) fprintf(stderr, "cooperative launch failed: %s (grid %d)\n", hipGetErrorString(e), grid);
#else
    for (int ph = 0; ph < NPHASE; ++ph) { p.ph_lo = ph; p.ph_hi = ph + 1; hipLaunchKernelGGL((mega<false>), dim3(grid), dim3(NT), LDS_BYTES, stream, p); }
#endif
}
```

Measured before the change: 2.206 ms.

## Split-K the decode-row GEMMs into fp32 slabs and pack per-head RWKV prep images

```diff
diff --git a/kernel.hip b/kernel.hip
--- a/kernel.hip
+++ b/kernel.hip
@@ -19,8 +19,8 @@
 __host__ __device__ __forceinline__ void stage_rc(int b, int& R, int& C) { const int st = b / 1024, sb = b % 1024, swz = sb ^ (((sb >> 9) & 1) << 5); R = (st >> 1) * 16 + swz / 64; C = (st & 1) * 32 + (swz % 64) / 2; }
 __host__ __device__ __forceinline__ int perm32(int rho) { const int n = rho >> 4, i = rho & 15; return 8 * (i >> 2) + 4 * n + (i & 3); }
 
-struct Unit { int pm, pn; };
-struct Gemm { const bf16_t* A; const bf16_t* Bt; int M, N, K; };
+struct Unit { int pm, pn, ks; };
+struct Gemm { const bf16_t* A; const bf16_t* Bt; int M, N, K, ld; };
 
 struct StaticOrder {
     int nM, nN, nwg, G, c;
@@ -29,12 +29,19 @@
         const long L = (long)i * G + c; if (L >= nwg) return false;
         int wgid = (int)L; { const int q = nwg / NXCD, r = nwg % NXCD, xcd = wgid % NXCD, off = wgid / NXCD; wgid = (xcd < r ? xcd * (q + 1) : r * (q + 1) + (xcd - r) * q) + off; }
         const int nig = WGM * nN, gid = wgid / nig, fm = gid * WGM, gsz = (nM - fm) < WGM ? (nM - fm) : WGM;
-        u.pm = fm + ((wgid % nig) % gsz); u.pn = (wgid % nig) / gsz; return true;
+        u.pm = fm + ((wgid % nig) % gsz); u.pn = (wgid % nig) / gsz; u.ks = 0; return true;
     }
     __device__ __forceinline__ void a_ready(const Unit&) const {}
     __device__ __forceinline__ void done(const Unit&) const {}
 };
 
+struct SplitOrder {
+    int nN, nsplit, nitems, G, c;
+    __host__ __device__ void init(int M, int N, int nsplit_, int G_, int c_) { nN = N / BM; nsplit = nsplit_; nitems = (M / BM) * nN * nsplit_; G = G_; c = c_; }
+    __host__ __device__ bool next(int i, Unit& u) const { const int L = i * G + c; if (L >= nitems) return false; u.ks = L % nsplit; const int t = L / nsplit; u.pn = t % nN; u.pm = t / nN; return true; }
+    __device__ __forceinline__ void a_ready(const Unit&) const {}
+    __device__ __forceinline__ void done(const Unit&) const {}
+};
 __device__ __forceinline__ unsigned cvt_pk_bf16(float lo, float hi) { unsigned r; asm volatile("v_cvt_pk_bf16_f32 %0, %1, %2" : "=v"(r) : "v"(lo), "v"(hi)); return r; }
 typedef float f32x2 __attribute__((ext_vector_type(2)));
 typedef unsigned u32x2 __attribute__((ext_vector_type(2)));
@@ -119,13 +126,13 @@
 };
 struct EpiF32 {
     static constexpr bool PERM = false, AFTER_DRAIN = false;
-    float* C; int ldc;
+    float* C; int ldc; size_t slab;
     __device__ __forceinline__ void operator()(const f32x4 (&acc)[2][2][4][2], const Unit& u, int wr, int wc, int fr, int fq) const {
         const int row0 = u.pm * BM + wr * 64 + fr, col0 = u.pn * BM + wc * 32 + 4 * fq;
 #pragma unroll
         for (int ai = 0; ai < 2; ++ai)
 #pragma unroll
-            for (int m = 0; m < 4; ++m) { float* rowp = C + (size_t)(row0 + ai * HALF + m * 16) * ldc + col0;
+            for (int m = 0; m < 4; ++m) { float* rowp = C + (size_t)u.ks * slab + (size_t)(row0 + ai * HALF + m * 16) * ldc + col0;
 #pragma unroll
                 for (int bj = 0; bj < 2; ++bj)
 #pragma unroll
@@ -168,9 +175,9 @@
     unsigned voffA[2], voffB[2];
 #pragma unroll
     for (int i = 0; i < 2; ++i) { int R, C; stage_rc(tid * 16 + i * 8192, R, C); const int Rb = Epi::PERM ? ((R & ~31) + perm32(R & 31)) : R;
-        voffA[i] = (unsigned)(R * K + C) * 2u; voffB[i] = (unsigned)(Rb * K + C) * 2u; }
+        voffA[i] = (unsigned)(R * g.ld + C) * 2u; voffB[i] = (unsigned)(Rb * g.ld + C) * 2u; }
     const size_t kstep = (size_t)(BK * 2);
-    const size_t hstep = (size_t)HALF * K * 2;
+    const size_t hstep = (size_t)HALF * g.ld * 2;
     const size_t tstep = 2 * hstep;
     const unsigned ldsw = (unsigned)wid * 1024u;
     const int aoff = lds_byte(wr * 64 + fr, fq * 8), boff = lds_byte(wc * 32 + fr, fq * 8);
@@ -198,7 +205,8 @@
 #pragma unroll
                 for (int n = 0; n < 2; ++n) acc[a][b][m][n] = (f32x4){0.f, 0.f, 0.f, 0.f};
     bf16x8 At[4][2], B0[2][2], B1[2][2];
-    const char* cA = (const char*)g.A + (size_t)cur.pm * tstep; const char* cB = (const char*)g.Bt + (size_t)cur.pn * tstep;
+    const size_t sstep = (size_t)K * 2;
+    const char* cA = (const char*)g.A + (size_t)cur.pm * tstep + (size_t)cur.ks * sstep; const char* cB = (const char*)g.Bt + (size_t)cur.pn * tstep + (size_t)cur.ks * sstep;
     S.a_ready(cur);
     if constexpr (SP2) {
         PG8_STAGE(PG8_SB(0, 0), cB, voffB); PG8_STAGE(PG8_SB(0, 1), cB + hstep, voffB); PG8_STAGE(PG8_SA(0, 0), cA, voffA); PG8_STAGE(PG8_SA(0, 1), cA + hstep, voffA);
@@ -215,7 +223,7 @@
     }
     for (;;) {
         const bool has_next = S.next(ui + 1, nxt);
-        const char* nA = has_next ? (const char*)g.A + (size_t)nxt.pm * tstep : cA; const char* nB = has_next ? (const char*)g.Bt + (size_t)nxt.pn * tstep : cB;
+        const char* nA = has_next ? (const char*)g.A + (size_t)nxt.pm * tstep + (size_t)nxt.ks * sstep : cA; const char* nB = has_next ? (const char*)g.Bt + (size_t)nxt.pn * tstep + (size_t)nxt.ks * sstep : cB;
         for (int t = 0; t < nt; t += 2) {
             const bool last = (t == nt - 2);
             const char* a1 = cA + (size_t)(t + 1) * kstep;
@@ -308,7 +316,9 @@
 constexpr size_t WS_UP = 503 * MiB;
 constexpr size_t WS_GLU = 719 * MiB, WS_PR = 737 * MiB;
 constexpr size_t WS_ACT = 719 * MiB;
-constexpr size_t WS_END = 820 * MiB;
+constexpr size_t WS_HIMG = 820 * MiB;
+constexpr size_t WS_SLAB = 822 * MiB, SLAB_F = (size_t)MS * D;
+constexpr size_t WS_END = 886 * MiB;
 constexpr size_t O_YP = 0, O_YS = 16777216, O_CP = 18874368, O_CS = 18997248, O_SP = 22929408, O_SS = 22943488, O_WP = 23394048, O_WS = 23656192,
                  O_FP = 32044800, O_FS = 32134912, O_MK = 35018496, O_MV = 37115648, O_END = 39212800;
 
@@ -469,9 +479,18 @@
         transpose_item(inp(P, I_WDOWN), 5632, 2048, (bf16*)(ws + WS_WDN), r / 32, r % 32, C.lane, MapId());
     }
     const int gt = C.bid * NT + C.tid, ngt = C.G * NT;
-    { bf16* d = (bf16*)(ws + WS_LW); const float* s = inp(P, I_WLORA); for (int i = gt; i < 1024 * 96; i += ngt) { const int n = i / 96, k = i - n * 96; d[i] = (bf16)f2bf(s[k * 1024 + n]); } }
-    { bf16* d = (bf16*)(ws + WS_LA); const float* s = inp(P, I_ALORA); for (int i = gt; i < 1024 * 96; i += ngt) { const int n = i / 96, k = i - n * 96; d[i] = (bf16)f2bf(s[k * 1024 + n]); } }
-    { bf16* d = (bf16*)(ws + WS_LG); const float* s = inp(P, I_GLORA); for (int i = gt; i < 1024 * 256; i += ngt) { const int n = i >> 8, k = i & 255; d[i] = (bf16)f2bf(s[k * 1024 + n]); } }
+    {   const float* s_w = inp(P, I_WLORA); const float* s_a = inp(P, I_ALORA); const float* s_g = inp(P, I_GLORA);
+        for (int i = gt; i < 1024 * 96; i += ngt) { const int n = i / 96, k = i - n * 96, h = n >> 6, r = n & 63;
+            bf16* img = (bf16*)(ws + WS_HIMG + (size_t)h * 65536);
+            img[r * 96 + k] = (bf16)f2bf(s_w[k * 1024 + n]); img[6144 + r * 96 + k] = (bf16)f2bf(s_a[k * 1024 + n]); }
+        for (int i = gt; i < 1024 * 256; i += ngt) { const int n = i >> 8, k = i & 255, h = n >> 6, r = n & 63;
+            bf16* img = (bf16*)(ws + WS_HIMG + (size_t)h * 65536);
+            img[12288 + r * 256 + (((k >> 3) ^ (r & 15)) << 3) + (k & 7)] = (bf16)f2bf(s_g[k * 1024 + n]); }
+        const float* mu = inp(P, I_MU); const float* kk = inp(P, I_KK); const float* a0 = inp(P, I_A0); const float* w0 = inp(P, I_W0); const float* ka = inp(P, I_KA); const float* rk = inp(P, I_RK);
+        for (int i = gt; i < 16 * 512; i += ngt) { const int h = i >> 9, ar = (i >> 6) & 7, j = i & 63;
+            const float* bp = ar == 0 ? mu : ar == 1 ? mu + 1024 : ar == 2 ? mu + 2048 : ar == 3 ? kk : ar == 4 ? a0 : ar == 5 ? w0 : ar == 6 ? ka : rk;
+            ((float*)(ws + WS_HIMG + (size_t)h * 65536 + 57344))[ar * 64 + j] = bp[h * 64 + j]; }
+    }
     SUBREP(7) for (int m = C.gw; m < M + 1024; m += C.NGW) {
         if (m < M) { const float* xr = m < MP ? inp(P, I_XP) + (size_t)m * D : inp(P, I_XS) + (size_t)(m - MP) * D; rms_row_bf16(xr, inp(P, I_NMIXPRE), (bf16*)(ws + WS_HB) + (size_t)m * D, C.lane); }
         else { const int r = m - M; rms_row_bf16(inp(P, I_MEM) + (size_t)r * D, inp(P, I_NMEM), (bf16*)(ws + WS_MB) + (size_t)r * D, C.lane); }
@@ -561,7 +580,12 @@
     return __builtin_bit_cast(bf16x8, o);
 }
 __device__ __forceinline__ float tanh_fast(float x) { return 1.0f - 2.0f / (1.0f + __expf(2.0f * x)); }
-constexpr int PBUF = 57344;
+constexpr int PBUF = 65536;
+__device__ __forceinline__ void mix4(const v2u cu, const v2u pu, const f32x4 m, float (&xs)[4]) {
+    float c_, p_;
+    c_ = bflo(cu.x); p_ = bflo(pu.x); xs[0] = c_ + (p_ - c_) * m[0]; c_ = bfhi(cu.x); p_ = bfhi(pu.x); xs[1] = c_ + (p_ - c_) * m[1];
+    c_ = bflo(cu.y); p_ = bflo(pu.y); xs[2] = c_ + (p_ - c_) * m[2]; c_ = bfhi(cu.y); p_ = bfhi(pu.y); xs[3] = c_ + (p_ - c_) * m[3];
+}
 template <int NH>
 __device__ __forceinline__ void prep_task(const Params& P, const Ctx& C, LAS unsigned char* lds, int rowblock, int hbase) {
     const int lane = C.lane, fr = lane & 15, fq = lane >> 4, row = rowblock * 128 + C.wave * 16 + fr;
@@ -570,13 +594,18 @@
     const bf16* prvp = curp - NRCP;
     if (row < MP) { if ((row & (SEQ - 1)) == 0) prvp = (const bf16*)(ws + WS_SHB) + (size_t)NBS * NRCP; }
     else { const int rs = row - MP; if ((rs & 7) == 0) prvp = (const bf16*)(ws + WS_SHB) + (size_t)(rs >> 3) * NRCP; }
-    const float* mup = inp(P, I_MU); const float* pkk = inp(P, I_KK); const float* pa0 = inp(P, I_A0); const float* pw0 = inp(P, I_W0); const float* pka = inp(P, I_KA); const float* prk = inp(P, I_RK);
-    const bf16* gw = (const bf16*)(ws + WS_LW); const bf16* ga = (const bf16*)(ws + WS_LA); const bf16* gg = (const bf16*)(ws + WS_LG);
-#define PREP_STAGE(h_, b_) do { int ll = lane; asm volatile("" : "+v"(ll)); _Pragma("unroll") for (int q = 0; q < 7; ++q) { const int i = C.wave + 8 * q; const int pi = 64 * i + ll; const bf16* src; \
-        if (i < 12) src = gw + (size_t)(h_) * 6144 + pi * 8; else if (i < 24) src = ga + (size_t)(h_) * 6144 + (pi - 768) * 8; \
-        else { const int p2_ = pi - 1536, r = p2_ >> 5, c = (p2_ & 31) ^ (r & 15); src = gg + (size_t)(h_) * 16384 + r * 256 + c * 8; } \
-        __builtin_amdgcn_global_load_lds((const unsigned*)src, (LAS unsigned*)(lds + (b_) * PBUF + i * 1024), 16, 0, 0); } } while (0)
+    const float* mup = inp(P, I_MU);
+    const unsigned char* himg = ws + WS_HIMG;
+#define PREP_STAGE(h_, b_) do { int ll = lane; asm volatile("" : "+v"(ll)); _Pragma("unroll") for (int q = 0; q < 8; ++q) { const int i = C.wave + 8 * q; \
+        __builtin_amdgcn_global_load_lds((const unsigned*)(himg + (size_t)(h_) * PBUF + i * 1024 + ll * 16), (LAS unsigned*)(lds + (b_) * PBUF + i * 1024), 16, 0, 0); } } while (0)
     PREP_STAGE(hbase, 0);
+    const int c00 = hbase * 64 + 4 * fq;
+    const bf16* c4 = curp + c00; const bf16* p4 = prvp + c00;
+    v2u cu[3][4], pu[3][4];
+#pragma unroll
+    for (int x = 0; x < 3; ++x)
+#pragma unroll
+        for (int nt = 0; nt < 4; ++nt) { cu[x][nt] = *(const v2u*)(c4 + 1024 * x + 16 * nt); pu[x][nt] = *(const v2u*)(p4 + 1024 * x + 16 * nt); }
     bf16x8 Aw[3], Aa[3], Ag[8];
     {   const bf16* c8 = curp + 3072 + 8 * fq; const bf16* p8 = prvp + 3072 + 8 * fq; const float* m8 = mup + 3072 + 8 * fq;
 #pragma unroll
@@ -593,18 +622,14 @@
 #pragma unroll
             for (int e = 0; e < 8; ++e) xs[e] = sigm(xs[e]);
             Ag[s] = pack8(xs); }
-        asm volatile("" ::: "memory");
     }
     asm volatile("s_waitcnt vmcnt(0)" ::: "memory");
     __syncthreads();
     constexpr size_t SS = SB_STRIDE / 2;
     const f32x4 z4 = (f32x4){0.f, 0.f, 0.f, 0.f};
-    const int c00 = hbase * 64 + 4 * fq;
-    const bf16* c4 = curp + c00; const bf16* p4 = prvp + c00; const float* m4 = mup + c00;
-    const float* qkk = pkk + c00; const float* qa0 = pa0 + c00; const float* qw0 = pw0 + c00; const float* qka = pka + c00; const float* qrk = prk + c00;
     bf16* sb = (bf16*)(ws + WS_SI) + (size_t)row * RW + c00; float* sw = (float*)(ws + WS_SW) + (size_t)row * RW + c00; bf16* gb = (bf16*)(ws + WS_G) + (size_t)row * RW + c00;
     float* bonp = (float*)(ws + WS_BON) + (size_t)row * RH + hbase;
-    const int lwo = fr * 192 + fq * 16, lgo = 24576 + fr * 512;
+    const int lwo = fr * 192 + fq * 16, lgo = 24576 + fr * 512, lpo = 57344 + fq * 16;
 #pragma unroll 1
     for (int hh = 0; hh < NH; ++hh) {
         if (hh + 1 < NH) PREP_STAGE(hbase + hh + 1, (hh + 1) & 1);
@@ -612,8 +637,8 @@
         float ss = 0.f;
 #pragma unroll
         for (int nt = 0; nt < 4; ++nt) {
-            float xk0[4]; XS4(c4, p4, m4, 1024 + 16 * nt, xk0);
-            const f32x4 kkw = *(const f32x4*)(qkk + 16 * nt);
+            float xk0[4]; mix4(cu[1][nt], pu[1][nt], *(const LAS f32x4*)(wb + lpo + 1 * 256 + nt * 64), xk0);
+            const f32x4 kkw = *(const LAS f32x4*)(wb + lpo + 3 * 256 + nt * 64);
 #pragma unroll
             for (int e = 0; e < 4; ++e) { const float t = xk0[e] * kkw[e]; ss += t * t; }
         }
@@ -622,7 +647,6 @@
         float bon = 0.f;
 #pragma unroll
         for (int nt = 0; nt < 4; ++nt) {
-            asm volatile("" ::: "memory");
             f32x4 accW = z4, accA = z4, accG = z4;
 #pragma unroll
             for (int s = 0; s < 3; ++s) { const bf16x8 bw = *(const LAS bf16x8*)(wb + lwo + nt * 3072 + s * 64), ba = *(const LAS bf16x8*)(wb + 12288 + lwo + nt * 3072 + s * 64);
@@ -630,9 +654,11 @@
 #pragma unroll
             for (int s = 0; s < 8; ++s) { const bf16x8 bg = *(const LAS bf16x8*)(wb + lgo + nt * 8192 + (((4 * s + fq) ^ fr) * 16)); accG = __builtin_amdgcn_mfma_f32_16x16x32_bf16(bg, Ag[s], accG, 0, 0, 0); }
             float xr[4], xv[4], xkk[4];
-            XS4(c4, p4, m4, 16 * nt, xr); XS4(c4, p4, m4, 1024 + 16 * nt, xkk); XS4(c4 + 2048, p4 + 2048, m4 + 2048, 16 * nt, xv);
-            const f32x4 w0 = *(const f32x4*)(qw0 + 16 * nt), ka = *(const f32x4*)(qka + 16 * nt), rk = *(const f32x4*)(qrk + 16 * nt);
-            const f32x4 kkw = *(const f32x4*)(qkk + 16 * nt), a0 = *(const f32x4*)(qa0 + 16 * nt);
+            mix4(cu[0][nt], pu[0][nt], *(const LAS f32x4*)(wb + lpo + 0 * 256 + nt * 64), xr);
+            mix4(cu[1][nt], pu[1][nt], *(const LAS f32x4*)(wb + lpo + 1 * 256 + nt * 64), xkk);
+            mix4(cu[2][nt], pu[2][nt], *(const LAS f32x4*)(wb + lpo + 2 * 256 + nt * 64), xv);
+            const f32x4 kkw = *(const LAS f32x4*)(wb + lpo + 3 * 256 + nt * 64), a0 = *(const LAS f32x4*)(wb + lpo + 4 * 256 + nt * 64), w0 = *(const LAS f32x4*)(wb + lpo + 5 * 256 + nt * 64);
+            const f32x4 ka = *(const LAS f32x4*)(wb + lpo + 6 * 256 + nt * 64), rk = *(const LAS f32x4*)(wb + lpo + 7 * 256 + nt * 64);
             f32x4 vw; float vk[4], va[4], vb[4];
 #pragma unroll
             for (int e = 0; e < 4; ++e) {
@@ -655,7 +681,12 @@
         }
         bon += __shfl_xor(bon, 16); bon += __shfl_xor(bon, 32);
         if (fq == 0) bonp[hh] = bon;
-        c4 += 64; p4 += 64; m4 += 64; qkk += 64; qa0 += 64; qw0 += 64; qka += 64; qrk += 64; sb += 64; sw += 64; gb += 64;
+        sb += 64; sw += 64; gb += 64;
+        if (hh + 1 < NH) { c4 += 64; p4 += 64;
+#pragma unroll
+            for (int x = 0; x < 3; ++x)
+#pragma unroll
+                for (int nt = 0; nt < 4; ++nt) { cu[x][nt] = *(const v2u*)(c4 + 1024 * x + 16 * nt); pu[x][nt] = *(const v2u*)(p4 + 1024 * x + 16 * nt); } }
         asm volatile("s_waitcnt vmcnt(0)" ::: "memory");
         __syncthreads();
     }
@@ -788,11 +819,13 @@
     *(v4u*)dst = (v4u){o[0], o[1], o[2], o[3]}; *(v4u*)(dst + 8) = (v4u){o[4], o[5], o[6], o[7]};
 }
 
-__device__ __forceinline__ void rowpass(const float* xa, const float* __restrict__ mix, const float* __restrict__ g1, float* xo,
+__device__ __forceinline__ void rowpass(const float* xa, const float* __restrict__ mix, int nslab, const float* __restrict__ g1, float* xo,
                                         const float* __restrict__ g2, bf16* __restrict__ hb, int lane) {
     f32x4 mv[8]; float s = 0.f;
 #pragma unroll
-    for (int j = 0; j < 8; ++j) { mv[j] = *(const f32x4*)(mix + 4 * (lane + 64 * j)); s += (mv[j][0] * mv[j][0] + mv[j][1] * mv[j][1]) + (mv[j][2] * mv[j][2] + mv[j][3] * mv[j][3]); }
+    for (int j = 0; j < 8; ++j) { mv[j] = *(const f32x4*)(mix + 4 * (lane + 64 * j));
+        for (int sl = 1; sl < nslab; ++sl) mv[j] += *(const f32x4*)(mix + sl * SLAB_F + 4 * (lane + 64 * j));
+        s += (mv[j][0] * mv[j][0] + mv[j][1] * mv[j][1]) + (mv[j][2] * mv[j][2] + mv[j][3] * mv[j][3]); }
     const float r = rsqrtf(wave_sum(s) * (1.0f / 2048.0f) + 1e-6f);
     float s2 = 0.f;
 #pragma unroll
@@ -889,16 +922,18 @@
 }
 __device__ __forceinline__ void attn_sample_task(const Params& P, const Ctx& C, LAS unsigned char* lds, int b, int h) {
     unsigned char* ws = wsbase(P);
-    const bf16* Qg = (const bf16*)(ws + WS_Q); bf16* Og = (bf16*)(ws + WS_O);
+    bf16* Og = (bf16*)(ws + WS_O);
     const float* CK = inp(P, I_CK); const float* CV = inp(P, I_CV);
     LAS float* sS = (LAS float*)lds;
     LAS float* sP = (LAS float*)(lds + 8192);
     const int row0 = MP + 8 * b;
     float qv[8][8];
 #pragma unroll
-    for (int q = 0; q < 8; ++q) { const bf16* qp = Qg + (size_t)(row0 + q) * D + h * XD;
-        const v2u a = *(const v2u*)(qp + 4 * C.lane), c2 = *(const v2u*)(qp + 256 + 4 * C.lane);
-        qv[q][0] = bflo(a.x); qv[q][1] = bfhi(a.x); qv[q][2] = bflo(a.y); qv[q][3] = bfhi(a.y); qv[q][4] = bflo(c2.x); qv[q][5] = bfhi(c2.x); qv[q][6] = bflo(c2.y); qv[q][7] = bfhi(c2.y); }
+    for (int q = 0; q < 8; ++q) { const float* qp = (const float*)(ws + WS_SLAB) + (size_t)(8 * b + q) * D + h * XD;
+        f32x4 a = *(const f32x4*)(qp + 4 * C.lane), c2 = *(const f32x4*)(qp + 256 + 4 * C.lane);
+        for (int sl = 1; sl < 8; ++sl) { a += *(const f32x4*)(qp + sl * SLAB_F + 4 * C.lane); c2 += *(const f32x4*)(qp + sl * SLAB_F + 256 + 4 * C.lane); }
+        a *= 0.06375871479f; c2 *= 0.06375871479f;
+        qv[q][0] = a[0]; qv[q][1] = a[1]; qv[q][2] = a[2]; qv[q][3] = a[3]; qv[q][4] = c2[0]; qv[q][5] = c2[1]; qv[q][6] = c2[2]; qv[q][7] = c2[3]; }
     for (int k0 = 0; k0 < 32; k0 += 4) {
         f32x4 ka[4], kb2[4];
 #pragma unroll
@@ -1021,10 +1056,10 @@
     for (int rep_ = 0; rep_ < NREP(0); ++rep_) if (IN(0)) { PH_CTX(); p0_prologue(P, C, lds); __syncthreads(); }
     SEAM(0);
     for (int rep_ = 0; rep_ < NREP(1); ++rep_) if (IN(1)) { PH_CTX();
-        { pg8::Gemm g{(const pg8::bf16_t*)(ws + WS_HB), (const pg8::bf16_t*)(ws + WS_WIN), M, NINP, D}; pg8::StaticOrder S; S.init(M, NINP, C.G, C.bid);
+        { pg8::Gemm g{(const pg8::bf16_t*)(ws + WS_HB), (const pg8::bf16_t*)(ws + WS_WIN), M, NINP, D, D}; pg8::StaticOrder S; S.init(M, NINP, C.G, C.bid);
           pg8::EpiIn E{(pg8::bf16_t*)(ws + WS_GLU), (pg8::bf16_t*)(ws + WS_PR), P.out + O_CP, P.out + O_CS, P.out + O_SP, P.out + O_SS};
           pg8::gemm_phase<pg8::EpiIn, pg8::StaticOrder, PG8_ALIGN, PG8_SP2>(lds, g, S, E); }
-        { pg8::Gemm g{(const pg8::bf16_t*)(ws + WS_MB), (const pg8::bf16_t*)(ws + WS_WKV), 1024, 4096, D}; pg8::StaticOrder S; S.init(1024, 4096, C.G, (C.bid + C.G - 24) % C.G);
+        { pg8::Gemm g{(const pg8::bf16_t*)(ws + WS_MB), (const pg8::bf16_t*)(ws + WS_WKV), 1024, 4096, D, D}; pg8::StaticOrder S; S.init(1024, 4096, C.G, (C.bid + C.G - 24) % C.G);
           pg8::EpiKV E{P.out + O_MK, P.out + O_MV, (pg8::bf16_t*)(ws + WS_KB), (pg8::bf16_t*)(ws + WS_VT)};
           pg8::gemm_phase<pg8::EpiKV, pg8::StaticOrder, PG8_ALIGN, PG8_SP2>(lds, g, S, E); }
     }
@@ -1045,42 +1080,57 @@
     SEAM(3);
     for (int rep_ = 0; rep_ < NREP(4); ++rep_) if (IN(4)) { PH_CTX(); for (int m = C.gw; m < M; m += C.NGW) post_row(P, m, C.lane); }
     SEAM(4);
-    for (int rep_ = 0; rep_ < NREP(5); ++rep_) if (IN(5)) { PH_CTX(); pg8::Gemm g{(const pg8::bf16_t*)(ws + WS_A2), (const pg8::bf16_t*)(ws + WS_WOUT), M, D, D}; pg8::StaticOrder S; S.init(M, D, C.G, C.bid);
-        pg8::EpiF32 E{(float*)(ws + WS_MIX), D}; pg8::gemm_phase<pg8::EpiF32, pg8::StaticOrder, PG8_ALIGN, PG8_SP2>(lds, g, S, E); }
+    for (int rep_ = 0; rep_ < NREP(5); ++rep_) if (IN(5)) { PH_CTX();
+        { pg8::Gemm g{(const pg8::bf16_t*)(ws + WS_A2), (const pg8::bf16_t*)(ws + WS_WOUT), MP, D, D, D}; pg8::StaticOrder S; S.init(MP, D, C.G, C.bid);
+          pg8::EpiF32 E{(float*)(ws + WS_MIX), D, 0}; pg8::gemm_phase<pg8::EpiF32, pg8::StaticOrder, PG8_ALIGN, PG8_SP2>(lds, g, S, E); }
+        { pg8::Gemm g{(const pg8::bf16_t*)(ws + WS_A2) + (size_t)MP * D, (const pg8::bf16_t*)(ws + WS_WOUT), MS, D, D / 8, D}; pg8::SplitOrder S; S.init(MS, D, 8, C.G, C.bid);
+          pg8::EpiF32 E{(float*)(ws + WS_SLAB), D, SLAB_F}; pg8::gemm_phase<pg8::EpiF32, pg8::SplitOrder, PG8_ALIGN, PG8_SP2>(lds, g, S, E); } }
     SEAM(5);
     for (int rep_ = 0; rep_ < NREP(6); ++rep_) if (IN(6)) { PH_CTX(); const float* xp = inp(P, I_XP); const float* xs = inp(P, I_XS); const float* g1 = inp(P, I_NMIXPOST); const float* g2 = inp(P, I_NXAPRE);
         for (int m = C.gw; m < M; m += C.NGW) { const float* xr = m < MP ? xp + (size_t)m * D : xs + (size_t)(m - MP) * D;
-        rowpass(xr, (const float*)(ws + WS_MIX) + (size_t)m * D, g1, (float*)(ws + WS_X1) + (size_t)m * D, g2, (bf16*)(ws + WS_HB) + (size_t)m * D, C.lane); } }
+        const float* mx = m < MP ? (const float*)(ws + WS_MIX) + (size_t)m * D : (const float*)(ws + WS_SLAB) + (size_t)(m - MP) * D;
+        rowpass(xr, mx, m < MP ? 1 : 8, g1, (float*)(ws + WS_X1) + (size_t)m * D, g2, (bf16*)(ws + WS_HB) + (size_t)m * D, C.lane); } }
     SEAM(6);
-    for (int rep_ = 0; rep_ < NREP(7); ++rep_) if (IN(7)) { PH_CTX(); pg8::Gemm g{(const pg8::bf16_t*)(ws + WS_HB), (const pg8::bf16_t*)(ws + WS_WQ), M, D, D}; pg8::StaticOrder S; S.init(M, D, C.G, C.bid);
-        pg8::EpiBf16S E{(pg8::bf16_t*)(ws + WS_Q), D, 0.06375871479f  , nullptr};
-        pg8::gemm_phase<pg8::EpiBf16S, pg8::StaticOrder, PG8_ALIGN, PG8_SP2>(lds, g, S, E); }
+    for (int rep_ = 0; rep_ < NREP(7); ++rep_) if (IN(7)) { PH_CTX();
+        { pg8::Gemm g{(const pg8::bf16_t*)(ws + WS_HB), (const pg8::bf16_t*)(ws + WS_WQ), MP, D, D, D}; pg8::StaticOrder S; S.init(MP, D, C.G, C.bid);
+          pg8::EpiBf16S E{(pg8::bf16_t*)(ws + WS_Q), D, 0.06375871479f  , nullptr};
+          pg8::gemm_phase<pg8::EpiBf16S, pg8::StaticOrder, PG8_ALIGN, PG8_SP2>(lds, g, S, E); }
+        { pg8::Gemm g{(const pg8::bf16_t*)(ws + WS_HB) + (size_t)MP * D, (const pg8::bf16_t*)(ws + WS_WQ), MS, D, D / 8, D}; pg8::SplitOrder S; S.init(MS, D, 8, C.G, C.bid);
+          pg8::EpiF32 E{(float*)(ws + WS_SLAB), D, SLAB_F}; pg8::gemm_phase<pg8::EpiF32, pg8::SplitOrder, PG8_ALIGN, PG8_SP2>(lds, g, S, E); } }
     SEAM(7);
     for (int rep_ = 0; rep_ < NREP(8); ++rep_) if (IN(8)) { PH_CTX();
         SUBREP(4) for (int tk = C.bid; tk < 256; tk += C.G) attn_prompt_task(P, C, lds, tk >> 6, (tk >> 4) & 3, tk & 15);
         SUBREP(5) for (int tk = C.bid; tk < 512; tk += C.G) attn_sample_task(P, C, lds, tk >> 2, tk & 3);
     }
     SEAM(8);
-    for (int rep_ = 0; rep_ < NREP(9); ++rep_) if (IN(9)) { PH_CTX(); pg8::Gemm g{(const pg8::bf16_t*)(ws + WS_O), (const pg8::bf16_t*)(ws + WS_WO), M, D, D}; pg8::StaticOrder S; S.init(M, D, C.G, C.bid);
-        pg8::EpiF32 E{(float*)(ws + WS_MIX), D}; pg8::gemm_phase<pg8::EpiF32, pg8::StaticOrder, PG8_ALIGN, PG8_SP2>(lds, g, S, E); }
+    for (int rep_ = 0; rep_ < NREP(9); ++rep_) if (IN(9)) { PH_CTX();
+        { pg8::Gemm g{(const pg8::bf16_t*)(ws + WS_O), (const pg8::bf16_t*)(ws + WS_WO), MP, D, D, D}; pg8::StaticOrder S; S.init(MP, D, C.G, C.bid);
+          pg8::EpiF32 E{(float*)(ws + WS_MIX), D, 0}; pg8::gemm_phase<pg8::EpiF32, pg8::StaticOrder, PG8_ALIGN, PG8_SP2>(lds, g, S, E); }
+        { pg8::Gemm g{(const pg8::bf16_t*)(ws + WS_O) + (size_t)MP * D, (const pg8::bf16_t*)(ws + WS_WO), MS, D, D / 8, D}; pg8::SplitOrder S; S.init(MS, D, 8, C.G, C.bid);
+          pg8::EpiF32 E{(float*)(ws + WS_SLAB), D, SLAB_F}; pg8::gemm_phase<pg8::EpiF32, pg8::SplitOrder, PG8_ALIGN, PG8_SP2>(lds, g, S, E); } }
     SEAM(9);
     for (int rep_ = 0; rep_ < NREP(10); ++rep_) if (IN(10)) { PH_CTX(); const float* g1 = inp(P, I_NXAPOST); const float* g2 = inp(P, I_NFFNPRE);
         for (int m = C.gw; m < M; m += C.NGW) { float* x1 = (float*)(ws + WS_X1) + (size_t)m * D;
-        rowpass(x1, (const float*)(ws + WS_MIX) + (size_t)m * D, g1, x1, g2, (bf16*)(ws + WS_HB) + (size_t)m * D, C.lane); } }
+        const float* mx = m < MP ? (const float*)(ws + WS_MIX) + (size_t)m * D : (const float*)(ws + WS_SLAB) + (size_t)(m - MP) * D;
+        rowpass(x1, mx, m < MP ? 1 : 8, g1, x1, g2, (bf16*)(ws + WS_HB) + (size_t)m * D, C.lane); } }
     SEAM(10);
-    for (int rep_ = 0; rep_ < NREP(11); ++rep_) if (IN(11)) { PH_CTX(); pg8::Gemm g{(const pg8::bf16_t*)(ws + WS_HB), (const pg8::bf16_t*)(ws + WS_WUP), M, DFF2, D}; pg8::StaticOrder S; S.init(M, DFF2, C.G, C.bid);
+    for (int rep_ = 0; rep_ < NREP(11); ++rep_) if (IN(11)) { PH_CTX(); pg8::Gemm g{(const pg8::bf16_t*)(ws + WS_HB), (const pg8::bf16_t*)(ws + WS_WUP), M, DFF2, D, D}; pg8::StaticOrder S; S.init(M, DFF2, C.G, C.bid);
         pg8::EpiBf16S E{(pg8::bf16_t*)(ws + WS_UP), DFF2, 1.0f, P.out + O_FP};
         pg8::gemm_phase<pg8::EpiBf16S, pg8::StaticOrder, PG8_ALIGN, PG8_SP2>(lds, g, S, E); }
     SEAM(11);
     for (int rep_ = 0; rep_ < NREP(12); ++rep_) if (IN(12)) { PH_CTX(); ffn_conv_act(P, C); }
     SEAM(12);
-    for (int rep_ = 0; rep_ < NREP(13); ++rep_) if (IN(13)) { PH_CTX(); pg8::Gemm g{(const pg8::bf16_t*)(ws + WS_ACT), (const pg8::bf16_t*)(ws + WS_WDN), M, D, DFF}; pg8::StaticOrder S; S.init(M, D, C.G, C.bid);
-        pg8::EpiF32 E{(float*)(ws + WS_MIX), D}; pg8::gemm_phase<pg8::EpiF32, pg8::StaticOrder, PG8_ALIGN, PG8_SP2>(lds, g, S, E); }
+    for (int rep_ = 0; rep_ < NREP(13); ++rep_) if (IN(13)) { PH_CTX();
+        { pg8::Gemm g{(const pg8::bf16_t*)(ws + WS_ACT), (const pg8::bf16_t*)(ws + WS_WDN), MP, D, DFF, DFF}; pg8::StaticOrder S; S.init(MP, D, C.G, C.bid);
+          pg8::EpiF32 E{(float*)(ws + WS_MIX), D, 0}; pg8::gemm_phase<pg8::EpiF32, pg8::StaticOrder, PG8_ALIGN, PG8_SP2>(lds, g, S, E); }
+        { pg8::Gemm g{(const pg8::bf16_t*)(ws + WS_ACT) + (size_t)MP * DFF, (const pg8::bf16_t*)(ws + WS_WDN), MS, D, DFF / 4, DFF}; pg8::SplitOrder S; S.init(MS, D, 4, C.G, (C.bid + 128) % C.G);
+          pg8::EpiF32 E{(float*)(ws + WS_SLAB), D, SLAB_F}; pg8::gemm_phase<pg8::EpiF32, pg8::SplitOrder, PG8_ALIGN, PG8_SP2>(lds, g, S, E); } }
     SEAM(13);
     for (int rep_ = 0; rep_ < NREP(14); ++rep_) if (IN(14)) { PH_CTX(); const float* g1 = inp(P, I_NFFNPOST);
         for (int m = C.gw; m < M; m += C.NGW) { const float* x2 = (const float*)(ws + WS_X1) + (size_t)m * D;
         float* yo = m < MP ? P.out + O_YP + (size_t)m * D : P.out + O_YS + (size_t)(m - MP) * D;
-        rowpass(x2, (const float*)(ws + WS_MIX) + (size_t)m * D, g1, yo, nullptr, nullptr, C.lane); } }
+        const float* mx = m < MP ? (const float*)(ws + WS_MIX) + (size_t)m * D : (const float*)(ws + WS_SLAB) + (size_t)(m - MP) * D;
+        rowpass(x2, mx, m < MP ? 1 : 4, g1, yo, nullptr, nullptr, C.lane); } }
 #undef IN
 #undef SEAM
 }
```

Result: no change. 2.177 ms (-1.3%).
